# Performance work log

Hardware: AMD Instinct MI355X
Metric: run time of the kernel (lower is better)

Reference implementation:

```python
"""Hybrid diffusion / flow-matching backbone layer over latent tokens with a context prefix.

One trunk layer (DEPTH of them, stacked weights) = two adaLN-modulated residual sub-layers:
  1) parallel token-mixer branches with sigmoid-gated merge (Griffin-style):
     - branch A: multi-head latent attention (DeepSeek-V3 style low-rank q / kv, decoupled
       rotary key with 2-D axial rotary over the latent grid, QK-norm); latent queries attend
       in one softmax to all latent keys + all context keys, context queries attend to context keys.
     - branch B: FNet Fourier mixing: Re(FFT2 over (positions, group channels)) per channel group,
       context and latent as separate sequences, then a linear map.
     One combined input projection feeds both branches and their gates; one output projection.
  2) expert-choice routed SwiGLU mixture of experts (16 experts, capacity factor 2), each
     sample's latent tokens (and each sample's context tokens) routed as their own set.
Inputs:  x (BATCH, SEQ, D_MODEL), c (BATCH, D_MODEL), ctx (BATCH, CTX_LEN, D_MODEL), c_ctx (D_MODEL,)
Output:  latent stream (BATCH, SEQ, D_MODEL)
"""
import jax, jax.numpy as jnp
from jax import lax

D_MODEL = 1024
BATCH = 32
SEQ = 2048
DEPTH = 1

GRID_W = 64
CTX_LEN = 256
MLA_HEADS = 8
QK_NOPE = 64
QK_ROPE = 32
QK_DIM = QK_NOPE + QK_ROPE
V_DIM = 64
Q_LORA = 384
KV_LORA = 256
ROPE_THETA = 10000.0
Q_BLOCK = 128
F_GROUPS = 4
F_GROUP_DIM = 128
D_F = F_GROUPS * F_GROUP_DIM
OFF_Q = 0
OFF_KV = OFF_Q + Q_LORA
OFF_KPE = OFF_KV + KV_LORA
OFF_F = OFF_KPE + QK_ROPE
OFF_GA = OFF_F + D_F
OFF_GB = OFF_GA + D_MODEL
N_IN = OFF_GB + D_MODEL
N_EXPERTS = 16
D_EXPERT = 512
CAPACITY_FACTOR = 2
EPS = 1e-6


def _rms(x, g):
    xf = x.astype(jnp.float32)
    y = xf * lax.rsqrt(jnp.mean(xf * xf, axis=-1, keepdims=True) + EPS)
    return (y * g.astype(jnp.float32)).astype(x.dtype)


def _modulate(h, shift, scale):
    return h * (1.0 + scale) + shift


def _axial_tables(pos_row, pos_col, dtype):
    half = QK_ROPE // 2
    n_freq = half // 2
    inv_freq = 1.0 / (ROPE_THETA ** (jnp.arange(n_freq, dtype=jnp.float32) / n_freq))

    def tab(pos):
        ang = pos.astype(jnp.float32)[:, None] * inv_freq[None, :]
        ang = jnp.concatenate([ang, ang], axis=-1)[None, :, None, :]
        return jnp.cos(ang).astype(dtype), jnp.sin(ang).astype(dtype)

    cr, sr = tab(pos_row)
    cc, scol = tab(pos_col)
    return cr, sr, cc, scol


def _rope_axis(x, cos, sin):
    x1, x2 = jnp.split(x, 2, axis=-1)
    return x * cos + jnp.concatenate([-x2, x1], axis=-1) * sin


def _rope_2d(x, tabs):
    cr, sr, cc, scol = tabs
    xr, xc = jnp.split(x, 2, axis=-1)
    return jnp.concatenate([_rope_axis(xr, cr, sr), _rope_axis(xc, cc, scol)], axis=-1)


def _mla_qkv(p, q_a_g, kv_a_g, w_q_up, w_kv_up, q_g, k_g, tabs):
    """p: combined projection (B, T, N_IN). Returns q, k (B,T,H,QK_DIM), v (B,T,H,V_DIM)."""
    B, T, _ = p.shape
    cq = _rms(p[..., OFF_Q:OFF_KV], q_a_g)
    ckv = _rms(p[..., OFF_KV:OFF_KPE], kv_a_g)
    k_pe = p[..., OFF_KPE:OFF_F]
    q = (cq @ w_q_up).reshape(B, T, MLA_HEADS, QK_DIM)
    kv = (ckv @ w_kv_up).reshape(B, T, MLA_HEADS, QK_NOPE + V_DIM)
    k_nope, v = kv[..., :QK_NOPE], kv[..., QK_NOPE:]
    k = jnp.concatenate([k_nope, jnp.broadcast_to(k_pe[:, :, None, :], (B, T, MLA_HEADS, QK_ROPE))], axis=-1)
    q = _rms(q, q_g)
    k = _rms(k, k_g)
    if tabs is not None:
        q = jnp.concatenate([q[..., :QK_NOPE], _rope_2d(q[..., QK_NOPE:], tabs)], axis=-1)
        k = jnp.concatenate([k[..., :QK_NOPE], _rope_2d(k[..., QK_NOPE:], tabs)], axis=-1)
    return q, k, v


def _attend_dense(q, k, v):
    s = jnp.einsum('bqhd,bkhd->bhqk', q, k, preferred_element_type=jnp.float32) * (QK_DIM ** -0.5)
    pr = jax.nn.softmax(s, axis=-1).astype(v.dtype)
    return jnp.einsum('bhqk,bkhd->bqhd', pr, v)


def _attend_latent(q, k_lat, v_lat, k_ctx, v_ctx):
    """Latent queries: one softmax over all latent keys + all context keys, swept in query blocks."""
    B, T, H, _ = q.shape
    k_all = jnp.concatenate([k_lat, k_ctx], axis=1)
    v_all = jnp.concatenate([v_lat, v_ctx], axis=1)
    nb = T // Q_BLOCK
    qb = jnp.moveaxis(q.reshape(B, nb, Q_BLOCK, H, QK_DIM), 1, 0)
    o = lax.map(lambda qi: _attend_dense(qi, k_all, v_all), qb)
    return jnp.moveaxis(o, 0, 1).reshape(B, T, H * V_DIM)


def _fourier(f):
    """Re(FFT2) over (positions, channels) of each channel group; f (B, T, D_F)."""
    B, T, _ = f.shape
    fg = f.reshape(B, T, F_GROUPS, F_GROUP_DIM).astype(jnp.float32)
    y = jnp.fft.fft2(fg, axes=(1, 3), norm="ortho").real
    return y.reshape(B, T, D_F).astype(f.dtype)


def _expert_choice(h, w_r, w_g, w_u, w_d):
    """Each expert picks its top-C tokens of each sample's set; h (B, T, D)."""
    B, T, D = h.shape
    cap = (CAPACITY_FACTOR * T) // N_EXPERTS
    logits = jnp.einsum('btd,de->bte', h, w_r, preferred_element_type=jnp.float32)
    aff = jax.nn.softmax(logits, axis=-1)
    gate, idx = lax.top_k(jnp.swapaxes(aff, 1, 2), cap)
    xe = jax.vmap(lambda hb, ib: hb[ib])(h, idx)
    a = jnp.einsum('becd,edf->becf', xe, w_g)
    u = jnp.einsum('becd,edf->becf', xe, w_u)
    ye = jnp.einsum('becf,efd->becd', jax.nn.silu(a) * u, w_d) * gate[..., None].astype(h.dtype)
    return jax.vmap(lambda yb, ib: jnp.zeros((T, D), yb.dtype).at[ib.reshape(-1)].add(yb.reshape(-1, D)))(ye, idx)


def _merge(p, attn_o, four_o, w_o_attn, w_fourier, w_out):
    ga = jax.nn.sigmoid(p[..., OFF_GA:OFF_GB])
    gb = jax.nn.sigmoid(p[..., OFF_GB:N_IN])
    return (ga * (attn_o @ w_o_attn) + gb * (four_o @ w_fourier)) @ w_out


def setup_inputs(seed: int = 0) -> dict:
    key = jax.random.key(seed)
    ks = jax.random.split(key, 24)
    L, D = DEPTH, D_MODEL

    def nrm(k, shape, fan_in, mult=1.0):
        return jax.random.normal(k, shape, jnp.float32) * (mult * fan_in ** -0.5)

    def gain(k, shape):
        return 1.0 + 0.02 * jax.random.normal(k, shape, jnp.float32)

    return {
        "x": jax.random.normal(ks[0], (BATCH, SEQ, D), jnp.float32),
        "c": jax.random.normal(ks[1], (BATCH, D), jnp.float32),
        "ctx": jax.random.normal(ks[2], (BATCH, CTX_LEN, D), jnp.float32),
        "c_ctx": 0.5 * jax.random.normal(ks[3], (D,), jnp.float32),
        "w_mod": nrm(ks[4], (L, D, 6 * D), D, 0.5),
        "b_mod": 0.02 * jax.random.normal(ks[5], (L, 6 * D), jnp.float32),
        "norm1_g": gain(ks[6], (L, D)),
        "w_in": nrm(ks[7], (L, D, N_IN), D),
        "q_a_norm_g": gain(ks[8], (L, Q_LORA)),
        "kv_a_norm_g": gain(ks[9], (L, KV_LORA)),
        "w_q_up": nrm(ks[10], (L, Q_LORA, MLA_HEADS * QK_DIM), Q_LORA),
        "w_kv_up": nrm(ks[11], (L, KV_LORA, MLA_HEADS * (QK_NOPE + V_DIM)), KV_LORA),
        "q_norm_g": gain(ks[12], (L, QK_DIM)),
        "k_norm_g": gain(ks[13], (L, QK_DIM)),
        "w_o_attn": nrm(ks[14], (L, MLA_HEADS * V_DIM, D), MLA_HEADS * V_DIM),
        "w_fourier": nrm(ks[15], (L, D_F, D), D_F),
        "w_out": nrm(ks[16], (L, D, D), D),
        "norm2_g": gain(ks[17], (L, D)),
        "w_router": nrm(ks[18], (L, D, N_EXPERTS), D),
        "w_e_gate": nrm(ks[19], (L, N_EXPERTS, D, D_EXPERT), D),
        "w_e_up": nrm(ks[20], (L, N_EXPERTS, D, D_EXPERT), D),
        "w_e_down": nrm(ks[21], (L, N_EXPERTS, D_EXPERT, D), D_EXPERT),
    }


def reference(x, c, ctx, c_ctx, w_mod, b_mod, norm1_g, w_in, q_a_norm_g, kv_a_norm_g,
              w_q_up, w_kv_up, q_norm_g, k_norm_g, w_o_attn, w_fourier, w_out, norm2_g,
              w_router, w_e_gate, w_e_up, w_e_down):
    T = x.shape[1]
    rows = T // GRID_W
    pos_row = jnp.repeat(jnp.arange(rows, dtype=jnp.int32), GRID_W)
    pos_col = jnp.tile(jnp.arange(GRID_W, dtype=jnp.int32), rows)
    tabs = _axial_tables(pos_row, pos_col, x.dtype)
    s_lat = jax.nn.silu(c)
    s_ctx = jax.nn.silu(c_ctx)

    for l in range(DEPTH):
        last = l == DEPTH - 1
        mod_l = (s_lat @ w_mod[l] + b_mod[l])[:, None, :]
        mod_c = s_ctx @ w_mod[l] + b_mod[l]
        sh1, sc1, g1, sh2, sc2, g2 = jnp.split(mod_l, 6, axis=-1)
        csh1, csc1, cg1, csh2, csc2, cg2 = jnp.split(mod_c, 6, axis=-1)

        h = _modulate(_rms(x, norm1_g[l]), sh1, sc1)
        hc = _modulate(_rms(ctx, norm1_g[l]), csh1, csc1)
        p = h @ w_in[l]
        pc = hc @ w_in[l]
        mla_w = (q_a_norm_g[l], kv_a_norm_g[l], w_q_up[l], w_kv_up[l], q_norm_g[l], k_norm_g[l])
        q, k, v = _mla_qkv(p, *mla_w, tabs)
        qc, kc, vc = _mla_qkv(pc, *mla_w, None)
        attn_lat = _attend_latent(q, k, v, kc, vc)
        four_lat = _fourier(p[..., OFF_F:OFF_GA])
        x = x + g1 * _merge(p, attn_lat, four_lat, w_o_attn[l], w_fourier[l], w_out[l])

        if not last:
            B = ctx.shape[0]
            attn_ctx = _attend_dense(qc, kc, vc).reshape(B, CTX_LEN, MLA_HEADS * V_DIM)
            four_ctx = _fourier(pc[..., OFF_F:OFF_GA])
            ctx = ctx + cg1 * _merge(pc, attn_ctx, four_ctx, w_o_attn[l], w_fourier[l], w_out[l])

        moe_w = (w_router[l], w_e_gate[l], w_e_up[l], w_e_down[l])
        h2 = _modulate(_rms(x, norm2_g[l]), sh2, sc2)
        x = x + g2 * _expert_choice(h2, *moe_w)
        if not last:
            hc2 = _modulate(_rms(ctx, norm2_g[l]), csh2, csc2)
            ctx = ctx + cg2 * _expert_choice(hc2, *moe_w)
    return x
```

## Files before the change

kernel.hip:

```cpp
#include <hip/hip_runtime.h>
#include <hip/hip_cooperative_groups.h>
#include <cstdio>
#include <cstring>
#include <cstdint>
namespace cg = cooperative_groups;

#define DI __device__ __forceinline__
typedef unsigned short bf16_t;
typedef short bf16x8 __attribute__((ext_vector_type(8)));
typedef float f32x16 __attribute__((ext_vector_type(16)));
#define MFMA(a, b, c) __builtin_amdgcn_mfma_f32_32x32x16_bf16((a), (b), (c), 0, 0, 0)

constexpr int NB = 32, SEQ = 2048, DM = 1024, NT = NB * SEQ, CTXL = 256, NC = NB * CTXL;
constexpr int NH = 8, QKD = 96, VD = 64, QL = 384, KVL = 256, NKEY = SEQ + CTXL;
constexpr int N_IN = 3232, NINP = 3328;
constexpr int NE = 16, DE = 512, CAP = 256;
constexpr float EPS = 1e-6f;
constexpr int LDQKV = 672, LDCKV = 288;
constexpr int SMEM_BYTES = 73728;

struct TJob {
  const float* src; bf16_t* dst; const float* scale;
  int K, ldS, n_off, n_cnt, dst_row0, mode, batch, tiles_n, tile_start, pad0;
  long src_bstride, dst_bstride;
};
constexpr int NJOBS = 11;

struct Params {
  const float *x, *c, *ctx, *c_ctx, *w_mod, *b_mod, *norm1_g, *q_norm_g, *k_norm_g, *norm2_g, *w_router;
  float* out;
  bf16_t *WinT, *WqT, *WkvT, *WoT, *WfT, *WoutT, *WguT, *WdT, *chanT, *posM;
  float *ropeTab, *mod;
  bf16_t *h, *pqkv, *pckv, *pf, *pg, *Q, *K, *Vt, *attn_o, *ABt, *four_o, *m, *h2, *hmid;
  float *aff, *gate;
  int* idx;
  int* inv;
  bf16_t* Y;
  TJob jobs[NJOBS];
  int n_ttiles, pad1;
};

typedef float f32x2v __attribute__((ext_vector_type(2)));
typedef __bf16 bf16x2v __attribute__((ext_vector_type(2)));
DI unsigned pk_bf16(float lo, float hi) { f32x2v v = {lo, hi}; bf16x2v b = __builtin_convertvector(v, bf16x2v); return __builtin_bit_cast(unsigned, b); }
DI int tid_() { int t = threadIdx.x; asm volatile("" : "+v"(t)); return t; }
DI float bf_lo(unsigned u) { return __uint_as_float(u << 16); }
DI float bf_hi(unsigned u) { return __uint_as_float(u & 0xffff0000u); }
DI float bf2f(bf16_t b) { return __uint_as_float(((unsigned)b) << 16); }
DI bf16_t f2bf(float f) { return (bf16_t)(pk_bf16(f, 0.f) & 0xffffu); }
DI float sigmoidf_(float x) { return 1.f / (1.f + __expf(-x)); }
DI int crow(int i, int hh) { return (i & 3) + 8 * (i >> 2) + 4 * hh; }
DI float wave_sum(float v) {
#pragma unroll
  for (int o = 32; o >= 1; o >>= 1) v += __shfl_xor(v, o);
  return v;
}
DI f32x16 zero16() { f32x16 z;
#pragma unroll
  for (int i = 0; i < 16; ++i) z[i] = 0.f; return z; }

DI void wait_vm0() { asm volatile("s_waitcnt vmcnt(0)" ::: "memory"); }
DI void wait_lgkm0() { asm volatile("s_waitcnt lgkmcnt(0)" ::: "memory"); }
DI void bar_() { __builtin_amdgcn_s_barrier(); }
DI void lds_sync() { wait_lgkm0(); bar_(); }
#define GLDS(gp, lp) __builtin_amdgcn_global_load_lds((const unsigned*)(gp), (__attribute__((address_space(3))) unsigned*)(lp), 16, 0, 0)
#define SB_ __builtin_amdgcn_sched_barrier(0)
constexpr int EPI_OFF = 32768;

template <int TM, int TN, int WM, int WN, bool SUMSQ, class AF, class BF, class AFN, class BFN>
DI void gemm_core2(f32x16 (&acc)[TM][TN], AF arow, BF brow, int K, char* smem, float& sumsq, bool pre, bool hasNext, AFN arowN, BFN browN) {
  constexpr int RA = 32 * TM * WM, RB = 32 * TN * WN, NA = RA / 32, NBR = RB / 32;
  constexpr int LDR = 128;
  constexpr int STAGE = 32768;
  static_assert((RA + RB) * LDR <= STAGE, "stage");
  static_assert(NBR == 4 && (NA == 3 || NA == 4), "loader shape");
  const int t = tid_(), lane = t & 63, w = t >> 6, r = lane & 31, hh = lane >> 5;
  const int wm = w % WM, wn = w / WM;
  const int row0 = t >> 3;
  const int c = (t & 7) ^ ((row0 >> 1) & 7);
  const bf16_t* pa0 = arow(row0) + c * 8; const bf16_t* pa1 = arow(row0 + 32) + c * 8; const bf16_t* pa2 = arow(row0 + 64) + c * 8;
  const bf16_t* pa3 = (NA > 3) ? arow(row0 + 96) + c * 8 : pa2;
  const bf16_t* pb0 = brow(row0) + c * 8; const bf16_t* pb1 = brow(row0 + 32) + c * 8; const bf16_t* pb2 = brow(row0 + 64) + c * 8; const bf16_t* pb3 = brow(row0 + 96) + c * 8;
  if (!pre) {
    char* l_ = smem + t * 16; char* m_ = l_ + RA * LDR;
    GLDS(pa0, l_); GLDS(pa1, l_ + 4096); GLDS(pa2, l_ + 8192); if (NA > 3) GLDS(pa3, l_ + 12288);
    GLDS(pb0, m_); GLDS(pb1, m_ + 4096); GLDS(pb2, m_ + 8192); GLDS(pb3, m_ + 12288);
  }
  wait_vm0(); bar_();
  const int nk = K >> 6;
  const int sw = (r >> 1) & 7;
  const int aoff = (wm * TM * 32 + r) * LDR, boff = RA * LDR + (wn * TN * 32 + r) * LDR;
  auto compute = [&](const char* cur, char* nxt, bool issue, const bf16_t* q0, const bf16_t* q1, const bf16_t* q2, const bf16_t* q3,
                     const bf16_t* s0, const bf16_t* s1, const bf16_t* s2, const bf16_t* s3) {
    const char* As = cur + aoff;
    const char* Bs = cur + boff;
    char* l_ = nxt + t * 16; char* m_ = l_ + RA * LDR;
    bf16x8 a0[TM], b0[TN], a1[TM], b1[TN];
#define LOADF(A_, B_, ks) do { const int po_ = (((ks) * 2 + hh) ^ sw) * 16; \
      _Pragma("unroll") for (int tm = 0; tm < TM; ++tm) A_[tm] = *(const bf16x8*)(As + tm * 32 * LDR + po_); \
      _Pragma("unroll") for (int tn = 0; tn < TN; ++tn) B_[tn] = *(const bf16x8*)(Bs + tn * 32 * LDR + po_); } while (0)
#define MMF(A_, B_) do { if (SUMSQ) { uint4 u = __builtin_bit_cast(uint4, B_[0]); \
        float e0 = bf_lo(u.x), e1 = bf_hi(u.x), e2 = bf_lo(u.y), e3 = bf_hi(u.y), e4 = bf_lo(u.z), e5 = bf_hi(u.z), e6 = bf_lo(u.w), e7 = bf_hi(u.w); \
        sumsq += e0 * e0 + e1 * e1 + e2 * e2 + e3 * e3 + e4 * e4 + e5 * e5 + e6 * e6 + e7 * e7; } \
      _Pragma("unroll") for (int tm = 0; tm < TM; ++tm) _Pragma("unroll") for (int tn = 0; tn < TN; ++tn) acc[tm][tn] = MFMA(A_[tm], B_[tn], acc[tm][tn]); } while (0)
    LOADF(a0, b0, 0);
    LOADF(a1, b1, 1);
    SB_;
    if (issue) { GLDS(q0, l_); GLDS(q1, l_ + 4096); }
    SB_;
    __builtin_amdgcn_s_setprio(1);
    MMF(a0, b0);
    LOADF(a0, b0, 2);
    SB_;
    if (issue) { GLDS(q2, l_ + 8192); if (NA > 3) GLDS(q3, l_ + 12288); }
    SB_;
    MMF(a1, b1);
    LOADF(a1, b1, 3);
    SB_;
    if (issue) { GLDS(s0, m_); GLDS(s1, m_ + 4096); }
    SB_;
    MMF(a0, b0);
    SB_;
    if (issue) { GLDS(s2, m_ + 8192); GLDS(s3, m_ + 12288); }
    SB_;
    MMF(a1, b1);
    __builtin_amdgcn_s_setprio(0);
  };
  for (int kt = 0; kt < nk - 1; ++kt) {
    const int ko = (kt + 1) * 64;
    SB_;
    compute(smem + (kt & 1) * STAGE, smem + ((kt + 1) & 1) * STAGE, true, pa0 + ko, pa1 + ko, pa2 + ko, pa3 + ko, pb0 + ko, pb1 + ko, pb2 + ko, pb3 + ko);
    SB_;
    wait_vm0(); bar_();
  }
  {
    const bf16_t *q0 = pa0, *q1 = pa0, *q2 = pa0, *q3 = pa0, *s0 = pa0, *s1 = pa0, *s2 = pa0, *s3 = pa0;
    if (hasNext) {
      q0 = arowN(row0) + c * 8; q1 = arowN(row0 + 32) + c * 8; q2 = arowN(row0 + 64) + c * 8; q3 = (NA > 3) ? arowN(row0 + 96) + c * 8 : q2;
      s0 = browN(row0) + c * 8; s1 = browN(row0 + 32) + c * 8; s2 = browN(row0 + 64) + c * 8; s3 = browN(row0 + 96) + c * 8;
    }
    SB_;
    compute(smem + ((nk - 1) & 1) * STAGE, smem, hasNext, q0, q1, q2, q3, s0, s1, s2, s3);
    SB_;
    lds_sync();
  }
}
template <int TM, int TN, int WM, int WN, bool SUMSQ, class AF, class BF>
DI void gemm_core(f32x16 (&acc)[TM][TN], AF arow, BF brow, int K, char* smem, float& sumsq) {
  gemm_core2<TM, TN, WM, WN, SUMSQ>(acc, arow, brow, K, smem, sumsq, false, false, arow, brow);
}

constexpr int LDT = 272;
template <class F>
DI void stage_tile(const f32x16 (&acc)[2][2], char* tile, F f) {
  const int t = tid_(), lane = t & 63, w = t >> 6, r = lane & 31, hh = lane >> 5;
  const int wm = w & 1, wn = w >> 1;
#pragma unroll
  for (int tm = 0; tm < 2; ++tm)
#pragma unroll
    for (int tn = 0; tn < 2; ++tn) {
      char* d = tile + (wn * 64 + tn * 32 + r) * LDT + (wm * 64 + tm * 32 + 4 * hh) * 2;
#pragma unroll
      for (int q = 0; q < 4; ++q) {
        uint2 o; o.x = pk_bf16(f(acc[tm][tn][4 * q]), f(acc[tm][tn][4 * q + 1])); o.y = pk_bf16(f(acc[tm][tn][4 * q + 2]), f(acc[tm][tn][4 * q + 3]));
        *(uint2*)(d + 16 * q) = o;
      }
    }
}
template <class RF>
DI void copy_tile(const char* tile, RF dst, int nch) {
  const int t = tid_(), ch = t & 15, r0 = t >> 4;
  if (ch < nch) {
#pragma unroll
    for (int i = 0; i < 8; ++i) {
      const int row = r0 + 16 * i;
      const uint4 v = *(const uint4*)(tile + row * LDT + ch * 16);
      *(uint4*)(dst(row) + ch * 8) = v;
    }
  }
}

DI void transpose_tile(const TJob& j, int tile, char* smem) {
  const int t = tid_();
  const int tpb = (j.K >> 6) * j.tiles_n;
  const int bi = tile / tpb, rem = tile % tpb;
  const int kt = rem / j.tiles_n, ntile = rem % j.tiles_n;
  const int k0 = kt * 64, n0 = ntile * 64;
  const float* src = j.src + (size_t)bi * j.src_bstride;
  bf16_t* dst = j.dst + (size_t)bi * j.dst_bstride;
  bf16_t* T = (bf16_t*)smem;
  const int nn = t & 63, kq = t >> 6;
  const bool nvalid = (n0 + nn) < j.n_cnt;
  __syncthreads();
#pragma unroll 4
  for (int i = 0; i < 16; ++i) {
    const int kk = kq + 4 * i;
    float v = 0.f;
    if (nvalid) {
      v = src[(size_t)(k0 + kk) * j.ldS + j.n_off + n0 + nn];
      if (j.scale) v *= j.scale[k0 + kk];
    }
    T[nn * 66 + kk] = f2bf(v);
  }
  __syncthreads();
  const int n = t >> 2, part = t & 3;
  if (n0 + n < j.n_cnt) {
    const unsigned* tp = (const unsigned*)(T + n * 66 + part * 16);
    uint4 o0, o1;
    o0.x = tp[0]; o0.y = tp[1]; o0.z = tp[2]; o0.w = tp[3];
    o1.x = tp[4]; o1.y = tp[5]; o1.z = tp[6]; o1.w = tp[7];
    const int f = n0 + n;
    int drow;
    if (j.mode == 0) drow = j.dst_row0 + f;
    else drow = (f >> 6) * 128 + ((f & 63) >> 5) * 64 + (j.mode == 2 ? 32 : 0) + (f & 31);
    uint4* dp = (uint4*)(dst + (size_t)drow * j.K + k0 + part * 16);
    dp[0] = o0; dp[1] = o1;
  }
}

DI void mod_item(const Params& p, int it, char* smem) {
  const int t = tid_(), cgi = t & 15, kg = t >> 4;
  const int j0 = it * 16;
  float* Ssm = (float*)smem;
  float* red = (float*)(smem + 33 * 128 * 4);
  float acc[33];
#pragma unroll
  for (int r = 0; r < 33; ++r) acc[r] = 0.f;
#pragma unroll 1
  for (int kc = 0; kc < 8; ++kc) {
    __syncthreads();
    for (int idx = t; idx < 33 * 128; idx += 256) {
      const int r = idx >> 7, kk = idx & 127;
      float v = (r < 32) ? p.c[r * DM + kc * 128 + kk] : p.c_ctx[kc * 128 + kk];
      Ssm[idx] = v * sigmoidf_(v);
    }
    __syncthreads();
#pragma unroll 1
    for (int kk = 0; kk < 8; kk += 4) {
      const int k = kc * 128 + kg * 8 + kk;
      const float w0 = p.w_mod[(size_t)(k + 0) * 6144 + j0 + cgi];
      const float w1 = p.w_mod[(size_t)(k + 1) * 6144 + j0 + cgi];
      const float w2 = p.w_mod[(size_t)(k + 2) * 6144 + j0 + cgi];
      const float w3 = p.w_mod[(size_t)(k + 3) * 6144 + j0 + cgi];
#pragma unroll
      for (int r = 0; r < 33; ++r) {
        const float4 s = *(const float4*)(Ssm + r * 128 + kg * 8 + kk);
        acc[r] += s.x * w0 + s.y * w1 + s.z * w2 + s.w * w3;
      }
    }
  }
  __syncthreads();
#pragma unroll
  for (int r = 0; r < 33; ++r) red[(kg * 33 + r) * 16 + cgi] = acc[r];
  __syncthreads();
  for (int idx = t; idx < 33 * 16; idx += 256) {
    const int r = idx >> 4, cc = idx & 15;
    float s = 0.f;
#pragma unroll
    for (int g = 0; g < 16; ++g) s += red[(g * 33 + r) * 16 + cc];
    p.mod[r * 6144 + j0 + cc] = s + p.b_mod[j0 + cc];
  }
}

DI void phase0(const Params& p, char* smem) {
  const int t = tid_();
  const int nMod = 384;
  const int nPos = 288;
  const int nMisc = 3;
  const int nT = p.n_ttiles;
  const int total = nMod + nT + nPos + nMisc;
  float* ctab = (float*)(smem + 65536 - 8192 - 1024);
  for (int j = t; j < 2048; j += 256) ctab[j] = cospif((float)j * (1.f / 1024.f));
  __syncthreads();
  for (int it = blockIdx.x; it < total; it += gridDim.x) {
    if (it < nMod) { mod_item(p, it, smem); continue; }
    int u = it - nMod;
    if (u < nT) {
      int jb = 0;
#pragma unroll 1
      for (int q = 1; q < NJOBS; ++q) if (u >= p.jobs[q].tile_start) jb = q;
      transpose_tile(p.jobs[jb], u - p.jobs[jb].tile_start, smem);
      continue;
    }
    u -= nT;
    if (u < nPos) {
      for (int e = t; e < 8 * 256; e += 256) {
        const int R = u * 8 + (e >> 8), c8 = (e & 255) * 8;
        const int part = R >= 1152 ? 1 : 0, k = R - part * 1152;
        float v[8];
#pragma unroll
        for (int q = 0; q < 8; ++q) {
          const int tt = c8 + q;
          v[q] = (k > 1024) ? 0.f : (part ? ctab[(k * tt - 512) & 2047] : ctab[(k * tt) & 2047]);
        }
        uint4 o; o.x = pk_bf16(v[0], v[1]); o.y = pk_bf16(v[2], v[3]); o.z = pk_bf16(v[4], v[5]); o.w = pk_bf16(v[6], v[7]);
        *(uint4*)(p.posM + (size_t)R * 2048 + c8) = o;
      }
      continue;
    }
    u -= nPos;
    if (u == 0) {
      for (int e = t; e < 256 * 128; e += 256) {
        const int m2 = e >> 7, cc = e & 127, mm = m2 & 127;
        float v = (m2 < 128) ? ctab[(mm * cc * 16) & 2047] : ctab[(mm * cc * 16 - 512) & 2047];
        p.chanT[e] = f2bf(v);
      }
    } else if (u == 1) {
      for (int e = t; e < 64 * 8; e += 256) {
        const int pos = e >> 3, jf = e & 7;
        const float inv = 1.0f / powf(10000.0f, (float)jf / 8.0f);
        const float ang = (float)pos * inv;
        p.ropeTab[e * 2 + 0] = cosf(ang);
        p.ropeTab[e * 2 + 1] = sinf(ang);
      }
    } else {
      uint4 z; z.x = z.y = z.z = z.w = 0u;
      uint4* dp = (uint4*)(p.WinT + (size_t)N_IN * DM);
      for (int e = t; e < (NINP - N_IN) * DM / 8; e += 256) dp[e] = z;
    }
  }
}

DI void phase1(const Params& p) {
  const int t_ = tid_(); const int lane = t_ & 63, w = t_ >> 6;
  const int gw = blockIdx.x * 4 + w, nw = gridDim.x * 4;
  for (int R0 = gw; R0 < NT + NC; R0 += 2 * nw) {
    const int R1 = R0 + nw; const bool has1 = R1 < NT + NC;
    const float* src0 = (R0 < NT) ? p.x + (size_t)R0 * DM : p.ctx + (size_t)(R0 - NT) * DM;
    const float* src1 = has1 ? ((R1 < NT) ? p.x + (size_t)R1 * DM : p.ctx + (size_t)(R1 - NT) * DM) : src0;
    const float* md0 = p.mod + ((R0 < NT) ? (R0 >> 11) : 32) * 6144;
    const float* md1 = p.mod + ((has1 && R1 < NT) ? (R1 >> 11) : 32) * 6144;
    float4 v0[4], v1[4]; float s0 = 0.f, s1 = 0.f;
#pragma unroll
    for (int i = 0; i < 4; ++i) { v0[i] = *(const float4*)(src0 + lane * 4 + 256 * i); v1[i] = *(const float4*)(src1 + lane * 4 + 256 * i); }
#pragma unroll
    for (int i = 0; i < 4; ++i) { s0 += v0[i].x * v0[i].x + v0[i].y * v0[i].y + v0[i].z * v0[i].z + v0[i].w * v0[i].w; s1 += v1[i].x * v1[i].x + v1[i].y * v1[i].y + v1[i].z * v1[i].z + v1[i].w * v1[i].w; }
    s0 = wave_sum(s0); s1 = wave_sum(s1);
    const float r0 = rsqrtf(s0 * (1.f / DM) + EPS), r1 = rsqrtf(s1 * (1.f / DM) + EPS);
#pragma unroll
    for (int i = 0; i < 4; ++i) {
      const int d = lane * 4 + 256 * i;
      const float4 g = *(const float4*)(p.norm1_g + d);
      {
        const float4 sh = *(const float4*)(md0 + d), sc = *(const float4*)(md0 + 1024 + d);
        uint2 o; o.x = pk_bf16(v0[i].x * r0 * g.x * (1.f + sc.x) + sh.x, v0[i].y * r0 * g.y * (1.f + sc.y) + sh.y);
        o.y = pk_bf16(v0[i].z * r0 * g.z * (1.f + sc.z) + sh.z, v0[i].w * r0 * g.w * (1.f + sc.w) + sh.w);
        *(uint2*)(p.h + (size_t)R0 * DM + d) = o;
      }
      if (has1) {
        const float4 sh = *(const float4*)(md1 + d), sc = *(const float4*)(md1 + 1024 + d);
        uint2 o; o.x = pk_bf16(v1[i].x * r1 * g.x * (1.f + sc.x) + sh.x, v1[i].y * r1 * g.y * (1.f + sc.y) + sh.y);
        o.y = pk_bf16(v1[i].z * r1 * g.z * (1.f + sc.z) + sh.z, v1[i].w * r1 * g.w * (1.f + sc.w) + sh.w);
        *(uint2*)(p.h + (size_t)R1 * DM + d) = o;
      }
    }
  }
}

DI void phase2(const Params& p, char* smem) {
  const int xcd = blockIdx.x & 7, jl = blockIdx.x >> 3, nl = gridDim.x >> 3;
  auto decode = [&](int L, int& tokTile, int& ft) {
    if (L < 1664) { const int tg = L / 208, rem = L % 208; ft = rem >> 3; tokTile = xcd * 64 + tg * 8 + (rem & 7); }
    else { const int u = L - 1664; tokTile = 512 + xcd * 8 + u / 3; const int q = u % 3; ft = (q == 2) ? 25 : 3 + q; }
  };
  bool pre = false;
  for (int L = jl; L < 1664 + 24; L += nl) {
    int tokTile, ft, tokTileN = 0, ftN = 0;
    decode(L, tokTile, ft);
    const bool lat = L < 1664;
    const int Ln = L + nl; const bool hasNext = Ln < 1664 + 24;
    if (hasNext) decode(Ln, tokTileN, ftN);
    f32x16 acc[2][2];
#pragma unroll
    for (int a = 0; a < 2; ++a)
#pragma unroll
      for (int b = 0; b < 2; ++b) acc[a][b] = zero16();
    const bf16_t* Ab = p.WinT + (size_t)ft * 128 * DM;
    const bf16_t* Bb = p.h + (size_t)tokTile * 128 * DM;
    const bf16_t* AbN = p.WinT + (size_t)ftN * 128 * DM;
    const bf16_t* BbN = p.h + (size_t)tokTileN * 128 * DM;
    float dummy = 0.f;
    gemm_core2<2, 2, 2, 2, false>(acc, [&](int row) { return Ab + (size_t)row * DM; }, [&](int row) { return Bb + (size_t)row * DM; }, DM, smem, dummy,
                                  pre, hasNext, [&](int row) { return AbN + (size_t)row * DM; }, [&](int row) { return BbN + (size_t)row * DM; });
    pre = hasNext;
    {
      bf16_t* base; int ld, nch = 16; bool sg = false;
      const int tok0 = tokTile * 128;
      if (lat) {
        if (ft < 5) { base = p.pqkv + (size_t)tok0 * LDQKV + ft * 128; ld = LDQKV; }
        else if (ft < 9) { base = p.pf + (size_t)tok0 * 512 + (ft - 5) * 128; ld = 512; }
        else if (ft < 25) { base = p.pg + (size_t)tok0 * 2048 + (ft - 9) * 128; ld = 2048; sg = true; }
        else { base = p.pqkv + (size_t)tok0 * LDQKV + 640; ld = LDQKV; nch = 4; }
      } else {
        const int ct0 = tok0 - NT;
        if (ft < 5) { base = p.pckv + (size_t)ct0 * LDCKV + (ft - 3) * 128; ld = LDCKV; }
        else { base = p.pckv + (size_t)ct0 * LDCKV + 256; ld = LDCKV; nch = 4; }
      }
      char* tile = smem + EPI_OFF;
      if (sg) stage_tile(acc, tile, [](float v) { return sigmoidf_(v); });
      else stage_tile(acc, tile, [](float v) { return v; });
      lds_sync();
      copy_tile(tile, [&](int row) { return base + (size_t)row * ld; }, nch);
    }
  }
}

DI void rope_pair(float& x1, float& x2, const float* tab) { const float c = tab[0], s = tab[1]; const float a = x1 * c - x2 * s, b = x2 * c + x1 * s; x1 = a; x2 = b; }

DI void phase3(const Params& p, char* smem) {
  const int t = tid_(), lane = t & 63, w = t >> 6, r = lane & 31, hh = lane >> 5;
  const int nKV = 576, nQ = 512, nCh = 512;
  const int xcd = blockIdx.x & 7, jl = blockIdx.x >> 3, nl = gridDim.x >> 3;
  for (int it = jl; it < nKV + nQ + nCh; it += nl) {
    if (it < nKV) {
      const int tl_ = it >> 3, hd = it & 7;
      const bool lat = tl_ < 64;
      const int tokTile = lat ? xcd * 64 + tl_ : 512 + xcd * 8 + (tl_ - 64);
      const bf16_t* Bb; int ldb; const bf16_t* kpeb;
      int b, key0;
      if (lat) { Bb = p.pqkv + (size_t)tokTile * 128 * LDQKV + QL; ldb = LDQKV; kpeb = p.pqkv + (size_t)tokTile * 128 * LDQKV + 640; b = tokTile >> 4; key0 = (tokTile & 15) * 128; }
      else { const int ct = tokTile - 512; Bb = p.pckv + (size_t)ct * 128 * LDCKV; ldb = LDCKV; kpeb = Bb + 256; b = ct >> 1; key0 = SEQ + (ct & 1) * 128; }
      const bf16_t* Ab = p.WkvT + (size_t)hd * 128 * KVL;
      f32x16 acc[4][1];
#pragma unroll
      for (int a = 0; a < 4; ++a) acc[a][0] = zero16();
      float sumsq = 0.f;
      gemm_core<4, 1, 1, 4, true>(acc, [&](int row) { return Ab + (size_t)row * KVL; }, [&](int row) { return Bb + (size_t)row * ldb; }, KVL, smem, sumsq);
      sumsq += __shfl_xor(sumsq, 32);
      const float ra = rsqrtf(sumsq * (1.f / KVL) + EPS);
      const int tl = w * 32 + r;
      const int key = key0 + tl;
      float kp[16];
#pragma unroll
      for (int q = 0; q < 4; ++q) {
        const uint2 u = *(const uint2*)(kpeb + (size_t)tl * ldb + 8 * q + 4 * hh);
        kp[4 * q + 0] = bf_lo(u.x); kp[4 * q + 1] = bf_hi(u.x); kp[4 * q + 2] = bf_lo(u.y); kp[4 * q + 3] = bf_hi(u.y);
      }
      float ss = 0.f;
#pragma unroll
      for (int tm = 0; tm < 4; ++tm)
#pragma unroll
        for (int i = 0; i < 16; ++i) { const float v = acc[tm][0][i] * ra; acc[tm][0][i] = v; if (tm < 2) ss += v * v; }
#pragma unroll
      for (int i = 0; i < 16; ++i) ss += kp[i] * kp[i];
      ss += __shfl_xor(ss, 32);
      const float rk = rsqrtf(ss * (1.f / QKD) + EPS);
#pragma unroll
      for (int i = 0; i < 16; ++i) kp[i] *= rk * p.k_norm_g[64 + crow(i, hh)];
      if (lat) {
        const int pos = key;
        const float* tr = p.ropeTab + ((pos >> 6) * 8 + 4 * hh) * 2;
        const float* tc = p.ropeTab + ((pos & 63) * 8 + 4 * hh) * 2;
#pragma unroll
        for (int i = 0; i < 4; ++i) { rope_pair(kp[i], kp[i + 4], tr + 2 * i); rope_pair(kp[8 + i], kp[12 + i], tc + 2 * i); }
      }
      {
        char* kt_ = smem; char* vt_ = smem + 128 * 208;
        char* kd = kt_ + tl * 208;
#pragma unroll
        for (int tm = 0; tm < 2; ++tm)
#pragma unroll
          for (int q = 0; q < 4; ++q) {
            const int f = tm * 32 + 8 * q + 4 * hh;
            const float4 g = *(const float4*)(p.k_norm_g + f);
            uint2 o; o.x = pk_bf16(acc[tm][0][4 * q] * rk * g.x, acc[tm][0][4 * q + 1] * rk * g.y); o.y = pk_bf16(acc[tm][0][4 * q + 2] * rk * g.z, acc[tm][0][4 * q + 3] * rk * g.w);
            *(uint2*)(kd + f * 2) = o;
          }
#pragma unroll
        for (int q = 0; q < 4; ++q) {
          uint2 o; o.x = pk_bf16(kp[4 * q], kp[4 * q + 1]); o.y = pk_bf16(kp[4 * q + 2], kp[4 * q + 3]);
          *(uint2*)(kd + (64 + 8 * q + 4 * hh) * 2) = o;
        }
#pragma unroll
        for (int tm = 2; tm < 4; ++tm)
#pragma unroll
          for (int i = 0; i < 16; ++i) *(bf16_t*)(vt_ + ((tm - 2) * 32 + crow(i, hh)) * 272 + tl * 2) = f2bf(acc[tm][0][i]);
        __syncthreads();
        bf16_t* Kg = p.K + ((size_t)(b * NH + hd) * NKEY + key0) * QKD;
#pragma unroll
        for (int i = 0; i < 6; ++i) {
          const int id = t + 256 * i, row = id / 12, ch = id % 12;
          *(uint4*)(Kg + row * QKD + ch * 8) = *(const uint4*)(kt_ + row * 208 + ch * 16);
        }
        bf16_t* Vg = p.Vt + (size_t)(b * NH + hd) * VD * NKEY + key0;
#pragma unroll
        for (int i = 0; i < 4; ++i) {
          const int row = (t >> 4) + 16 * i, ch = t & 15;
          *(uint4*)(Vg + (size_t)row * NKEY + ch * 8) = *(const uint4*)(vt_ + row * 272 + ch * 16);
        }
        __syncthreads();
      }
    } else if (it < nKV + nQ) {
      const int u = it - nKV;
      const int tokTile = xcd * 64 + (u >> 3), hd = u & 7;
      const bf16_t* Bb = p.pqkv + (size_t)tokTile * 128 * LDQKV;
      const bf16_t* Ab = p.WqT + (size_t)hd * QKD * QL;
      f32x16 acc[3][1];
#pragma unroll
      for (int a = 0; a < 3; ++a) acc[a][0] = zero16();
      float sumsq = 0.f;
      gemm_core<3, 1, 1, 4, true>(acc, [&](int row) { return Ab + (size_t)row * QL; }, [&](int row) { return Bb + (size_t)row * LDQKV; }, QL, smem, sumsq);
      sumsq += __shfl_xor(sumsq, 32);
      const float ra = rsqrtf(sumsq * (1.f / QL) + EPS);
      const int tl = w * 32 + r;
      const int b = tokTile >> 4, pos = (tokTile & 15) * 128 + tl;
      float ss = 0.f;
#pragma unroll
      for (int tm = 0; tm < 3; ++tm)
#pragma unroll
        for (int i = 0; i < 16; ++i) { const float v = acc[tm][0][i] * ra; acc[tm][0][i] = v; ss += v * v; }
      ss += __shfl_xor(ss, 32);
      const float rh = rsqrtf(ss * (1.f / QKD) + EPS);
#pragma unroll
      for (int tm = 0; tm < 3; ++tm)
#pragma unroll
        for (int q = 0; q < 4; ++q) {
          const float4 g = *(const float4*)(p.q_norm_g + tm * 32 + 8 * q + 4 * hh);
          acc[tm][0][4 * q] *= rh * g.x; acc[tm][0][4 * q + 1] *= rh * g.y; acc[tm][0][4 * q + 2] *= rh * g.z; acc[tm][0][4 * q + 3] *= rh * g.w;
        }
      {
        const float* tr = p.ropeTab + ((pos >> 6) * 8 + 4 * hh) * 2;
        const float* tc = p.ropeTab + ((pos & 63) * 8 + 4 * hh) * 2;
#pragma unroll
        for (int i = 0; i < 4; ++i) {
          float a0 = acc[2][0][i], a1 = acc[2][0][i + 4], c0 = acc[2][0][8 + i], c1 = acc[2][0][12 + i];
          rope_pair(a0, a1, tr + 2 * i); rope_pair(c0, c1, tc + 2 * i);
          acc[2][0][i] = a0; acc[2][0][i + 4] = a1; acc[2][0][8 + i] = c0; acc[2][0][12 + i] = c1;
        }
      }
      const float qs = 0.10206207261596575f * 1.4426950408889634f;
      {
        char* qd = smem + tl * 208;
#pragma unroll
        for (int tm = 0; tm < 3; ++tm)
#pragma unroll
          for (int q = 0; q < 4; ++q) {
            uint2 o; o.x = pk_bf16(acc[tm][0][4 * q] * qs, acc[tm][0][4 * q + 1] * qs); o.y = pk_bf16(acc[tm][0][4 * q + 2] * qs, acc[tm][0][4 * q + 3] * qs);
            *(uint2*)(qd + (tm * 32 + 8 * q + 4 * hh) * 2) = o;
          }
        __syncthreads();
        bf16_t* Qg = p.Q + ((size_t)(b * NH + hd) * SEQ + (tokTile & 15) * 128) * QKD;
#pragma unroll
        for (int i = 0; i < 6; ++i) {
          const int id = t + 256 * i, row = id / 12, ch = id % 12;
          *(uint4*)(Qg + row * QKD + ch * 8) = *(const uint4*)(smem + row * 208 + ch * 16);
        }
        __syncthreads();
      }
    } else {
      const int u = it - nKV - nQ;
      const int ft = u & 1, tt = (u >> 1) & 15, g = (u >> 5) & 3, b = xcd * 4 + (u >> 7);
      const int wm = w & 1, wn = w >> 1;
      const bf16_t* Ab = p.chanT + (size_t)ft * 128 * 128;
      const bf16_t* Bb = p.pf + (size_t)(b * SEQ + tt * 128) * 512 + g * 128;
      f32x16 acc[2][2];
#pragma unroll
      for (int a = 0; a < 2; ++a)
#pragma unroll
        for (int c = 0; c < 2; ++c) acc[a][c] = zero16();
      float dummy = 0.f;
      gemm_core<2, 2, 2, 2, false>(acc, [&](int row) { return Bb + (size_t)row * 512; }, [&](int row) { return Ab + (size_t)row * 128; }, 128, smem, dummy);
      stage_tile(acc, smem, [](float v) { return v; });
      __syncthreads();
      bf16_t* dst0 = p.ABt + ((size_t)(b * 512 + g * 128)) * 4096 + ft * 2048 + tt * 128;
      copy_tile(smem, [&](int row) { return dst0 + (size_t)row * 4096; }, 16);
      __syncthreads();
    }
  }
}

DI void attn_item(const Params& p, int it, char* smem) {
  const int t = tid_(), lane = t & 63, w = t >> 6, r = lane & 31, hh = lane >> 5;
  const int qt = it & 15, bh = it >> 4;
  constexpr int KROW = 208, VROW = 136, KBYTES = 64 * KROW, STAGE = KBYTES + 64 * VROW;
  const bf16_t* Kb = p.K + (size_t)bh * NKEY * QKD;
  const bf16_t* Vb = p.Vt + (size_t)bh * VD * NKEY;
  const int qpos = qt * 128 + w * 32 + r;
  const bf16_t* Qp = p.Q + ((size_t)bh * SEQ + qpos) * QKD + hh * 8;
  bf16x8 qf[6];
#pragma unroll
  for (int c = 0; c < 6; ++c) qf[c] = *(const bf16x8*)(Qp + c * 16);
  f32x16 o[2]; o[0] = zero16(); o[1] = zero16();
  float mrun = -INFINITY, lrun = 0.f;
  const int kid0 = t, kid1 = t + 256, kid2 = t + 512;
  const int kgo0 = (kid0 / 12) * QKD + (kid0 % 12) * 8, kgo1 = (kid1 / 12) * QKD + (kid1 % 12) * 8, kgo2 = (kid2 / 12) * QKD + (kid2 % 12) * 8;
  const int klo0 = (kid0 / 12) * KROW + (kid0 % 12) * 16, klo1 = (kid1 / 12) * KROW + (kid1 % 12) * 16, klo2 = (kid2 / 12) * KROW + (kid2 % 12) * 16;
  const int vid0 = t, vid1 = t + 256;
  const int vgo0 = (vid0 >> 3) * NKEY + (vid0 & 7) * 8, vgo1 = (vid1 >> 3) * NKEY + (vid1 & 7) * 8;
  const int vlo0 = KBYTES + (vid0 >> 3) * VROW + (vid0 & 7) * 16, vlo1 = KBYTES + (vid1 >> 3) * VROW + (vid1 & 7) * 16;
  uint4 rk0, rk1, rk2, rv0, rv1;
  rk0 = *(const uint4*)(Kb + kgo0); rk1 = *(const uint4*)(Kb + kgo1); rk2 = *(const uint4*)(Kb + kgo2);
  rv0 = *(const uint4*)(Vb + vgo0); rv1 = *(const uint4*)(Vb + vgo1);
  __builtin_amdgcn_sched_barrier(0);
#define ATT_STORE(base) do { \
    *(uint4*)((base) + klo0) = rk0; *(uint4*)((base) + klo1) = rk1; *(uint4*)((base) + klo2) = rk2; \
    { uint2* d = (uint2*)((base) + vlo0); d[0] = make_uint2(rv0.x, rv0.y); d[1] = make_uint2(rv0.z, rv0.w); } \
    { uint2* d = (uint2*)((base) + vlo1); d[0] = make_uint2(rv1.x, rv1.y); d[1] = make_uint2(rv1.z, rv1.w); } } while (0)
  ATT_STORE(smem);
  __syncthreads();
  constexpr int NKT = NKEY / 64;
  for (int kt = 0; kt < NKT; ++kt) {
    const char* cur = smem + (kt & 1) * STAGE;
    const bool more = kt + 1 < NKT;
    if (more) {
      const bf16_t* kn = Kb + (size_t)(kt + 1) * 64 * QKD; const bf16_t* vn = Vb + (kt + 1) * 64;
      rk0 = *(const uint4*)(kn + kgo0); rk1 = *(const uint4*)(kn + kgo1); rk2 = *(const uint4*)(kn + kgo2);
      rv0 = *(const uint4*)(vn + vgo0); rv1 = *(const uint4*)(vn + vgo1);
    }
    __builtin_amdgcn_sched_barrier(0);
    f32x16 s[2];
#pragma unroll
    for (int t2 = 0; t2 < 2; ++t2) {
      s[t2] = zero16();
      const char* kp = cur + (t2 * 32 + r) * KROW + hh * 16;
#pragma unroll
      for (int c = 0; c < 6; ++c) { const bf16x8 kf = *(const bf16x8*)(kp + c * 32); s[t2] = MFMA(kf, qf[c], s[t2]); }
    }
    __builtin_amdgcn_sched_barrier(0);
    float mx = s[0][0];
#pragma unroll
    for (int i = 0; i < 16; ++i) { mx = fmaxf(mx, s[0][i]); mx = fmaxf(mx, s[1][i]); }
    mx = fmaxf(mx, __shfl_xor(mx, 32));
    const float mnew = fmaxf(mrun, mx);
    const float alpha = __builtin_amdgcn_exp2f(mrun - mnew);
    mrun = mnew;
    float ls = 0.f;
#pragma unroll
    for (int t2 = 0; t2 < 2; ++t2)
#pragma unroll
      for (int i = 0; i < 16; ++i) { const float e = __builtin_amdgcn_exp2f(s[t2][i] - mnew); s[t2][i] = e; ls += e; }
    lrun = lrun * alpha + ls;
#pragma unroll
    for (int i = 0; i < 16; ++i) { o[0][i] *= alpha; o[1][i] *= alpha; }
    __builtin_amdgcn_sched_barrier(0);
#pragma unroll
    for (int t2 = 0; t2 < 2; ++t2)
#pragma unroll
      for (int s2 = 0; s2 < 2; ++s2) {
        uint4 pu;
        pu.x = pk_bf16(s[t2][8 * s2 + 0], s[t2][8 * s2 + 1]); pu.y = pk_bf16(s[t2][8 * s2 + 2], s[t2][8 * s2 + 3]);
        pu.z = pk_bf16(s[t2][8 * s2 + 4], s[t2][8 * s2 + 5]); pu.w = pk_bf16(s[t2][8 * s2 + 6], s[t2][8 * s2 + 7]);
        const bf16x8 pb = __builtin_bit_cast(bf16x8, pu);
#pragma unroll
        for (int vt = 0; vt < 2; ++vt) {
          const char* vp = cur + KBYTES + (vt * 32 + r) * VROW + (t2 * 32 + 16 * s2 + 4 * hh) * 2;
          const uint2 lo = *(const uint2*)(vp), hi = *(const uint2*)(vp + 16);
          uint4 vu; vu.x = lo.x; vu.y = lo.y; vu.z = hi.x; vu.w = hi.y;
          o[vt] = MFMA(__builtin_bit_cast(bf16x8, vu), pb, o[vt]);
        }
      }
    __builtin_amdgcn_sched_barrier(0);
    if (more) { char* nxt = smem + ((kt + 1) & 1) * STAGE; ATT_STORE(nxt); }
    __syncthreads();
  }
  lrun += __shfl_xor(lrun, 32);
  const float inv = 1.f / lrun;
  const int b = bh >> 3, hd = bh & 7;
  bf16_t* od = p.attn_o + (size_t)(b * SEQ + qpos) * 512 + hd * 64;
#pragma unroll
  for (int vt = 0; vt < 2; ++vt)
#pragma unroll
    for (int q = 0; q < 4; ++q) {
      uint2 ou; ou.x = pk_bf16(o[vt][4 * q] * inv, o[vt][4 * q + 1] * inv); ou.y = pk_bf16(o[vt][4 * q + 2] * inv, o[vt][4 * q + 3] * inv);
      *(uint2*)(od + vt * 32 + 8 * q + 4 * hh) = ou;
    }
}

DI void phase4(const Params& p, char* smem) {
  const int t = tid_(), lane = t & 63, w = t >> 6, r = lane & 31, hh = lane >> 5;
  const int nDft = 144, nAtt = 512;
  const int xcd = blockIdx.x & 7, jl = blockIdx.x >> 3, nl = gridDim.x >> 3;
  bool dftPre = false;
  for (int it = jl; it < nDft + nAtt; it += nl) {
    if (it < nDft) {
      const int bl = it / 36, rem = it % 36, ct = rem / 9, kt = rem % 9, b = xcd * 4 + bl;
      const int wm = w & 1, wn = w >> 1;
      const bf16_t* Ab = p.ABt + (size_t)(b * 512 + ct * 128) * 4096;
      const bf16_t* Cb = p.posM + (size_t)kt * 128 * 2048;
      const bf16_t* Sb = p.posM + (size_t)(1152 + kt * 128) * 2048;
      f32x16 acc1[2][2], acc2[2][2];
#pragma unroll
      for (int a = 0; a < 2; ++a)
#pragma unroll
        for (int c = 0; c < 2; ++c) { acc1[a][c] = zero16(); acc2[a][c] = zero16(); }
      float dummy = 0.f;
      const int itn = it + nl; const bool hasNext = itn < nDft;
      const int remn = itn % 36, ctn = remn / 9, ktn = remn % 9, bn = xcd * 4 + itn / 36;
      const bf16_t* AbN = p.ABt + (size_t)(bn * 512 + ctn * 128) * 4096;
      const bf16_t* CbN = p.posM + (size_t)ktn * 128 * 2048;
      gemm_core2<2, 2, 2, 2, false>(acc1, [&](int row) { return Ab + (size_t)row * 4096; }, [&](int row) { return Cb + (size_t)row * 2048; }, 2048, smem, dummy,
                                    dftPre, true, [&](int row) { return Ab + (size_t)row * 4096 + 2048; }, [&](int row) { return Sb + (size_t)row * 2048; });
      gemm_core2<2, 2, 2, 2, false>(acc2, [&](int row) { return Ab + (size_t)row * 4096 + 2048; }, [&](int row) { return Sb + (size_t)row * 2048; }, 2048, smem, dummy,
                                    true, hasNext, [&](int row) { return AbN + (size_t)row * 4096; }, [&](int row) { return CbN + (size_t)row * 2048; });
      dftPre = hasNext;
      const float sc = 1.f / 512.f;
#pragma unroll
      for (int tm = 0; tm < 2; ++tm)
#pragma unroll
        for (int tn = 0; tn < 2; ++tn) {
          const int kpos = kt * 128 + wn * 64 + tn * 32 + r;
          const int moff = ct * 128 + wm * 64 + tm * 32 + 4 * hh;
          if (kpos <= 1024) {
            bf16_t* d = p.four_o + (size_t)(b * SEQ + kpos) * 512 + moff;
#pragma unroll
            for (int q = 0; q < 4; ++q) {
              uint2 ou; ou.x = pk_bf16((acc1[tm][tn][4 * q] - acc2[tm][tn][4 * q]) * sc, (acc1[tm][tn][4 * q + 1] - acc2[tm][tn][4 * q + 1]) * sc);
              ou.y = pk_bf16((acc1[tm][tn][4 * q + 2] - acc2[tm][tn][4 * q + 2]) * sc, (acc1[tm][tn][4 * q + 3] - acc2[tm][tn][4 * q + 3]) * sc);
              *(uint2*)(d + 8 * q) = ou;
            }
          }
          if (kpos >= 1 && kpos <= 1023) {
            bf16_t* d = p.four_o + (size_t)(b * SEQ + 2048 - kpos) * 512 + moff;
#pragma unroll
            for (int q = 0; q < 4; ++q) {
              uint2 ou; ou.x = pk_bf16((acc1[tm][tn][4 * q] + acc2[tm][tn][4 * q]) * sc, (acc1[tm][tn][4 * q + 1] + acc2[tm][tn][4 * q + 1]) * sc);
              ou.y = pk_bf16((acc1[tm][tn][4 * q + 2] + acc2[tm][tn][4 * q + 2]) * sc, (acc1[tm][tn][4 * q + 3] + acc2[tm][tn][4 * q + 3]) * sc);
              *(uint2*)(d + 8 * q) = ou;
            }
          }
        }
    } else {
      attn_item(p, xcd * 512 + (it - nDft), smem);
    }
  }
}

DI void phase5(const Params& p, char* smem) {
  const int t = tid_(), lane = t & 63, w = t >> 6, r = lane & 31, hh = lane >> 5;
  const int wm = w & 1, wn = w >> 1;
  const int xcd = blockIdx.x & 7, jl = blockIdx.x >> 3, nl = gridDim.x >> 3;
  for (int L = jl; L < 512; L += nl) {
    const int tokTile = xcd * 64 + (L >> 6) * 8 + (L & 7), nt = (L >> 3) & 7;
    f32x16 acc1[2][2], acc2[2][2];
#pragma unroll
    for (int a = 0; a < 2; ++a)
#pragma unroll
      for (int c = 0; c < 2; ++c) { acc1[a][c] = zero16(); acc2[a][c] = zero16(); }
    float dummy = 0.f;
    {
      const bf16_t* Ab = p.WoT + (size_t)nt * 128 * 512; const bf16_t* Bb = p.attn_o + (size_t)tokTile * 128 * 512;
      gemm_core<2, 2, 2, 2, false>(acc1, [&](int row) { return Ab + (size_t)row * 512; }, [&](int row) { return Bb + (size_t)row * 512; }, 512, smem, dummy);
    }
    {
      const bf16_t* Ab = p.WfT + (size_t)nt * 128 * 512; const bf16_t* Bb = p.four_o + (size_t)tokTile * 128 * 512;
      gemm_core<2, 2, 2, 2, false>(acc2, [&](int row) { return Ab + (size_t)row * 512; }, [&](int row) { return Bb + (size_t)row * 512; }, 512, smem, dummy);
    }
    {
      char* t1 = smem; char* t2 = smem + 128 * LDT;
      stage_tile(acc1, t1, [](float v) { return v; });
      stage_tile(acc2, t2, [](float v) { return v; });
      __syncthreads();
      const int ch = t & 15, r0 = t >> 4;
#pragma unroll
      for (int i = 0; i < 8; ++i) {
        const int row = r0 + 16 * i;
        const size_t tok = (size_t)tokTile * 128 + row;
        const uint4 u1 = *(const uint4*)(t1 + row * LDT + ch * 16), u2 = *(const uint4*)(t2 + row * LDT + ch * 16);
        const uint4 ga = *(const uint4*)(p.pg + tok * 2048 + nt * 128 + ch * 8), gb = *(const uint4*)(p.pg + tok * 2048 + 1024 + nt * 128 + ch * 8);
        uint4 o;
        o.x = pk_bf16(bf_lo(ga.x) * bf_lo(u1.x) + bf_lo(gb.x) * bf_lo(u2.x), bf_hi(ga.x) * bf_hi(u1.x) + bf_hi(gb.x) * bf_hi(u2.x));
        o.y = pk_bf16(bf_lo(ga.y) * bf_lo(u1.y) + bf_lo(gb.y) * bf_lo(u2.y), bf_hi(ga.y) * bf_hi(u1.y) + bf_hi(gb.y) * bf_hi(u2.y));
        o.z = pk_bf16(bf_lo(ga.z) * bf_lo(u1.z) + bf_lo(gb.z) * bf_lo(u2.z), bf_hi(ga.z) * bf_hi(u1.z) + bf_hi(gb.z) * bf_hi(u2.z));
        o.w = pk_bf16(bf_lo(ga.w) * bf_lo(u1.w) + bf_lo(gb.w) * bf_lo(u2.w), bf_hi(ga.w) * bf_hi(u1.w) + bf_hi(gb.w) * bf_hi(u2.w));
        *(uint4*)(p.m + tok * DM + nt * 128 + ch * 8) = o;
      }
      __syncthreads();
    }
  }
}

DI void phase6(const Params& p, char* smem) {
  const int t = tid_(), lane = t & 63, w = t >> 6, r = lane & 31, hh = lane >> 5;
  const int wm = w & 1, wn = w >> 1;
  const int xcd = blockIdx.x & 7, jl = blockIdx.x >> 3, nl = gridDim.x >> 3;
  for (int L = jl; L < 512; L += nl) {
    const int tokTile = xcd * 64 + (L >> 6) * 8 + (L & 7), nt = (L >> 3) & 7;
    f32x16 acc[2][2];
#pragma unroll
    for (int a = 0; a < 2; ++a)
#pragma unroll
      for (int c = 0; c < 2; ++c) acc[a][c] = zero16();
    float dummy = 0.f;
    const bf16_t* Wb = p.WoutT + (size_t)nt * 128 * DM; const bf16_t* Mb = p.m + (size_t)tokTile * 128 * DM;
    gemm_core<2, 2, 2, 2, false>(acc, [&](int row) { return Wb + (size_t)row * DM; }, [&](int row) { return Mb + (size_t)row * DM; }, DM, smem, dummy);
#pragma unroll
    for (int tm = 0; tm < 2; ++tm)
#pragma unroll
      for (int tn = 0; tn < 2; ++tn) {
        char* d = smem + (wn * 64 + tn * 32 + r) * 528 + (wm * 64 + tm * 32 + 4 * hh) * 4;
#pragma unroll
        for (int q = 0; q < 4; ++q) *(float4*)(d + 32 * q) = make_float4(acc[tm][tn][4 * q], acc[tm][tn][4 * q + 1], acc[tm][tn][4 * q + 2], acc[tm][tn][4 * q + 3]);
      }
    __syncthreads();
    {
      const int ch = t & 31, r0 = t >> 5;
      const float4 g = *(const float4*)(p.mod + (tokTile >> 4) * 6144 + 2048 + nt * 128 + ch * 4);
#pragma unroll 4
      for (int i = 0; i < 16; ++i) {
        const int row = r0 + 8 * i;
        const float4 a = *(const float4*)(smem + row * 528 + ch * 16);
        const size_t o = ((size_t)tokTile * 128 + row) * DM + nt * 128 + ch * 4;
        const float4 xv = *(const float4*)(p.x + o);
        *(float4*)(p.out + o) = make_float4(xv.x + g.x * a.x, xv.y + g.y * a.y, xv.z + g.z * a.z, xv.w + g.w * a.w);
      }
    }
    __syncthreads();
  }
}

DI void phase7(const Params& p, char* smem) {
  const int t = tid_(), lane = t & 63, w = t >> 6;
  float* wr = (float*)smem;
  for (int idx = t; idx < DM * NE; idx += 256) { const int d = idx >> 4, e = idx & 15; wr[e * DM + d] = p.w_router[idx]; }
  __syncthreads();
  const int gw = blockIdx.x * 4 + w, nw = gridDim.x * 4;
  for (int R = gw; R < NT; R += nw) {
    asm volatile("" ::: "memory");
    const float* src = p.out + (size_t)R * DM;
    const int b = R >> 11;
    const float* md = p.mod + b * 6144;
    float4 v[4]; float ss = 0.f;
#pragma unroll
    for (int i = 0; i < 4; ++i) { v[i] = *(const float4*)(src + lane * 4 + 256 * i); ss += v[i].x * v[i].x + v[i].y * v[i].y + v[i].z * v[i].z + v[i].w * v[i].w; }
    ss = wave_sum(ss);
    const float rr = rsqrtf(ss * (1.f / DM) + EPS);
#pragma unroll
    for (int i = 0; i < 4; ++i) {
      const int d = lane * 4 + 256 * i;
      const float4 g = *(const float4*)(p.norm2_g + d);
      const float4 sh = *(const float4*)(md + 3072 + d);
      const float4 sc = *(const float4*)(md + 4096 + d);
      v[i].x = v[i].x * rr * g.x * (1.f + sc.x) + sh.x;
      v[i].y = v[i].y * rr * g.y * (1.f + sc.y) + sh.y;
      v[i].z = v[i].z * rr * g.z * (1.f + sc.z) + sh.z;
      v[i].w = v[i].w * rr * g.w * (1.f + sc.w) + sh.w;
      uint2 o; o.x = pk_bf16(v[i].x, v[i].y); o.y = pk_bf16(v[i].z, v[i].w);
      *(uint2*)(p.h2 + (size_t)R * DM + d) = o;
    }
    float a[16];
#pragma unroll
    for (int e = 0; e < 16; ++e) {
      float s = 0.f;
#pragma unroll
      for (int i = 0; i < 4; ++i) { const float4 wv = *(const float4*)(wr + e * DM + lane * 4 + 256 * i); s += v[i].x * wv.x + v[i].y * wv.y + v[i].z * wv.z + v[i].w * wv.w; }
      a[e] = s;
      if ((e & 3) == 3) __builtin_amdgcn_sched_barrier(0);
    }
    float a8[8], a4[4], a2[2], a1;
    {
      const bool up = lane & 32;
#pragma unroll
      for (int j = 0; j < 8; ++j) { const float send = up ? a[j] : a[j + 8]; const float keep = up ? a[j + 8] : a[j]; a8[j] = keep + __shfl_xor(send, 32); }
    }
    {
      const bool up = lane & 16;
#pragma unroll
      for (int j = 0; j < 4; ++j) { const float send = up ? a8[j] : a8[j + 4]; const float keep = up ? a8[j + 4] : a8[j]; a4[j] = keep + __shfl_xor(send, 16); }
    }
    {
      const bool up = lane & 8;
#pragma unroll
      for (int j = 0; j < 2; ++j) { const float send = up ? a4[j] : a4[j + 2]; const float keep = up ? a4[j + 2] : a4[j]; a2[j] = keep + __shfl_xor(send, 8); }
    }
    {
      const bool up = lane & 4;
      const float send = up ? a2[0] : a2[1]; const float keep = up ? a2[1] : a2[0]; a1 = keep + __shfl_xor(send, 4);
    }
    a1 += __shfl_xor(a1, 2);
    a1 += __shfl_xor(a1, 1);
    float mx = a1;
#pragma unroll
    for (int o = 4; o <= 32; o <<= 1) mx = fmaxf(mx, __shfl_xor(mx, o));
    const float ex = __expf(a1 - mx);
    float sm = ex;
#pragma unroll
    for (int o = 4; o <= 32; o <<= 1) sm += __shfl_xor(sm, o);
    if ((lane & 3) == 0) {
      const int e = (lane >> 2) & 15;
      p.aff[((size_t)(b * NE + e)) * SEQ + (R & 2047)] = ex / sm;
    }
  }
}

DI void phase8(const Params& p) {
  const int t_ = tid_(); const int lane = t_ & 63, w = t_ >> 6;
  const int gw = blockIdx.x * 4 + w, nw = gridDim.x * 4;
  for (int pr = gw; pr < NB * NE; pr += nw) {
    const float* a = p.aff + (size_t)pr * SEQ;
    unsigned u[32];
#pragma unroll
    for (int q = 0; q < 32; ++q) u[q] = __float_as_uint(a[q * 64 + lane]);
    unsigned thr = 0;
    for (int bit = 30; bit >= 0; --bit) {
      const unsigned cand = thr | (1u << bit);
      int cnt = 0;
#pragma unroll
      for (int q = 0; q < 32; ++q) cnt += __popcll(__ballot(u[q] >= cand));
      if (cnt >= CAP) thr = cand;
    }
    int ngt = 0;
#pragma unroll
    for (int q = 0; q < 32; ++q) ngt += __popcll(__ballot(u[q] > thr));
    int cgt = 0, ceq = 0;
    int* io = p.idx + pr * CAP; float* go = p.gate + pr * CAP;
    int* iv = p.inv + (size_t)pr * SEQ;
#pragma unroll
    for (int q = 0; q < 32; ++q) {
      const bool gt = u[q] > thr, eq = u[q] == thr;
      const unsigned long long mg = __ballot(gt), me = __ballot(eq);
      const unsigned long long below = (1ull << lane) - 1ull;
      int myslot = -1;
      if (gt) { const int s = cgt + __popcll(mg & below); io[s] = q * 64 + lane; go[s] = __uint_as_float(u[q]); myslot = s; }
      if (eq) { const int s = ngt + ceq + __popcll(me & below); if (s < CAP) { io[s] = q * 64 + lane; go[s] = __uint_as_float(u[q]); myslot = s; } }
      iv[q * 64 + lane] = myslot;
      cgt += __popcll(mg); ceq += __popcll(me);
    }
  }
}

DI void phase9(const Params& p, char* smem) {
  const int t = tid_(), lane = t & 63, w = t >> 6, r = lane & 31, hh = lane >> 5;
  const int wm = w & 1, wn = w >> 1;
  const int xcd = blockIdx.x & 7, jl = blockIdx.x >> 3, nl = gridDim.x >> 3;
  for (int L = jl; L < 1024; L += nl) {
    const int e = xcd * 2 + (L >> 9), rem = L & 511, ft = (rem >> 3) & 7, st = rem & 1, b = (rem >> 6) * 4 + ((rem & 7) >> 1);
    const int be = b * NE + e;
    const bf16_t* Ab = p.WguT + ((size_t)e * 1024 + ft * 128) * DM;
    const int* ib = p.idx + be * CAP + st * 128;
    const bf16_t* hb = p.h2 + (size_t)b * SEQ * DM;
    f32x16 acc[2][2];
#pragma unroll
    for (int a = 0; a < 2; ++a)
#pragma unroll
      for (int c = 0; c < 2; ++c) acc[a][c] = zero16();
    float dummy = 0.f;
    gemm_core<2, 2, 2, 2, false>(acc, [&](int row) { return Ab + (size_t)row * DM; }, [&](int row) { return hb + (size_t)ib[row] * DM; }, DM, smem, dummy);
    {
#pragma unroll
      for (int tn = 0; tn < 2; ++tn) {
        char* d = smem + (wn * 64 + tn * 32 + r) * 144 + (wm * 32 + 4 * hh) * 2;
#pragma unroll
        for (int q = 0; q < 4; ++q) {
          float v[4];
#pragma unroll
          for (int j = 0; j < 4; ++j) { const float g = acc[0][tn][4 * q + j], uu = acc[1][tn][4 * q + j]; v[j] = g * sigmoidf_(g) * uu; }
          uint2 ou; ou.x = pk_bf16(v[0], v[1]); ou.y = pk_bf16(v[2], v[3]);
          *(uint2*)(d + 16 * q) = ou;
        }
      }
      __syncthreads();
      const int ch = t & 7, r0 = t >> 3;
#pragma unroll
      for (int i = 0; i < 4; ++i) {
        const int row = r0 + 32 * i;
        const uint4 v = *(const uint4*)(smem + row * 144 + ch * 16);
        *(uint4*)(p.hmid + ((size_t)be * CAP + st * 128 + row) * DE + ft * 64 + ch * 8) = v;
      }
      __syncthreads();
    }
  }
}

DI void phase10(const Params& p, char* smem) {
  const int t = tid_(), lane = t & 63, w = t >> 6, r = lane & 31, hh = lane >> 5;
  const int wm = w & 1, wn = w >> 1;
  const int xcd = blockIdx.x & 7, jl = blockIdx.x >> 3, nl = gridDim.x >> 3;
  for (int L = jl; L < 1024; L += nl) {
    const int e = xcd * 2 + (L >> 9), rem = L & 511, nt = (rem >> 3) & 7, st = rem & 1, b = (rem >> 6) * 4 + ((rem & 7) >> 1);
    const int be = b * NE + e;
    const bf16_t* Hb = p.hmid + ((size_t)be * CAP + st * 128) * DE;
    const bf16_t* Wb = p.WdT + ((size_t)e * DM + nt * 128) * DE;
    f32x16 acc[2][2];
#pragma unroll
    for (int a = 0; a < 2; ++a)
#pragma unroll
      for (int c = 0; c < 2; ++c) acc[a][c] = zero16();
    float dummy = 0.f;
    gemm_core<2, 2, 2, 2, false>(acc, [&](int row) { return Wb + (size_t)row * DE; }, [&](int row) { return Hb + (size_t)row * DE; }, DE, smem, dummy);
    stage_tile(acc, smem, [](float v) { return v; });
    __syncthreads();
    bf16_t* yb = p.Y + ((size_t)be * CAP + st * 128) * DM + nt * 128;
    copy_tile(smem, [&](int row) { return yb + (size_t)row * DM; }, 16);
    __syncthreads();
  }
}

DI void phase11(const Params& p) {
  const int t_ = tid_(); const int lane = t_ & 63, w = t_ >> 6;
  const int gw = blockIdx.x * 4 + w, nw = gridDim.x * 4;
  for (int R = gw; R < NT; R += nw) {
    const int b = R >> 11, tq = R & 2047;
    const int myslot = (lane < NE) ? p.inv[((size_t)(b * NE + lane)) * SEQ + tq] : -1;
    unsigned long long mask = __ballot(myslot >= 0);
    if (mask == 0ull) continue;
    float4 a[4];
#pragma unroll
    for (int i = 0; i < 4; ++i) a[i] = make_float4(0.f, 0.f, 0.f, 0.f);
    while (mask) {
      const int e = __ffsll((long long)mask) - 1; mask &= mask - 1ull;
      const int slot = __shfl(myslot, e);
      const float g = p.gate[(b * NE + e) * CAP + slot];
      const bf16_t* y = p.Y + ((size_t)(b * NE + e) * CAP + slot) * DM + lane * 4;
#pragma unroll
      for (int i = 0; i < 4; ++i) {
        const uint2 u = *(const uint2*)(y + 256 * i);
        a[i].x += g * bf_lo(u.x); a[i].y += g * bf_hi(u.x); a[i].z += g * bf_lo(u.y); a[i].w += g * bf_hi(u.y);
      }
    }
    const float* g2 = p.mod + b * 6144 + 5120;
    float* o = p.out + (size_t)R * DM;
#pragma unroll
    for (int i = 0; i < 4; ++i) {
      const int d = lane * 4 + 256 * i;
      const float4 gv = *(const float4*)(g2 + d);
      float4 xv = *(float4*)(o + d);
      xv.x += gv.x * a[i].x; xv.y += gv.y * a[i].y; xv.z += gv.z * a[i].z; xv.w += gv.w * a[i].w;
      *(float4*)(o + d) = xv;
    }
  }
}

__global__ void __launch_bounds__(256, 2) mega_kernel(Params p) {
  cg::grid_group grid = cg::this_grid();
  __shared__ __attribute__((aligned(16))) char smem[SMEM_BYTES];
#ifndef REPMASK
#define REPMASK 0
#endif
#define RUNPH(k, call) for (int rep_ = 0; rep_ < (((REPMASK) >> (k)) & 1) + 1; ++rep_) { call; grid.sync(); }
  RUNPH(0, phase0(p, smem))
  RUNPH(1, phase1(p))
  RUNPH(2, phase2(p, smem))
  RUNPH(3, phase3(p, smem))
  RUNPH(4, phase4(p, smem))
  RUNPH(5, phase5(p, smem))
  RUNPH(6, phase6(p, smem))
  RUNPH(7, phase7(p, smem))
  RUNPH(8, phase8(p))
  RUNPH(9, phase9(p, smem))
  phase10(p, smem);
  grid.sync();
  phase11(p);
}

static inline size_t align_up(size_t v, size_t a) { return (v + a - 1) / a * a; }

extern "C" void kernel_launch(void* const* d_in, const int* in_sizes, int n_in,
                              void* d_out, int out_size, void* d_ws, size_t ws_size,
                              hipStream_t stream) {
  static int grid_blocks = 0;
  if (!grid_blocks) {
    int dev = 0, cus = 0, per_cu = 0;
    (void)hipGetDevice(&dev);
    (void)hipDeviceGetAttribute(&cus, hipDeviceAttributeMultiprocessorCount, dev);
    (void)hipOccupancyMaxActiveBlocksPerMultiprocessor(&per_cu, mega_kernel, 256, 0);
    if (per_cu > 2) per_cu = 2;
    if (per_cu < 1) per_cu = 1;
    grid_blocks = (cus * per_cu) & ~7;
    if (grid_blocks < 8) grid_blocks = 8;
  }
  Params p;
  memset(&p, 0, sizeof(p));
  const float* x = (const float*)d_in[0];
  p.x = x; p.c = (const float*)d_in[1]; p.ctx = (const float*)d_in[2]; p.c_ctx = (const float*)d_in[3];
  p.w_mod = (const float*)d_in[4]; p.b_mod = (const float*)d_in[5]; p.norm1_g = (const float*)d_in[6];
  const float* w_in = (const float*)d_in[7];
  const float* q_a_g = (const float*)d_in[8];
  const float* kv_a_g = (const float*)d_in[9];
  const float* w_q_up = (const float*)d_in[10];
  const float* w_kv_up = (const float*)d_in[11];
  p.q_norm_g = (const float*)d_in[12]; p.k_norm_g = (const float*)d_in[13];
  const float* w_o_attn = (const float*)d_in[14];
  const float* w_fourier = (const float*)d_in[15];
  const float* w_out = (const float*)d_in[16];
  p.norm2_g = (const float*)d_in[17]; p.w_router = (const float*)d_in[18];
  const float* w_e_gate = (const float*)d_in[19];
  const float* w_e_up = (const float*)d_in[20];
  const float* w_e_down = (const float*)d_in[21];
  p.out = (float*)d_out;

  char* base = (char*)d_ws; size_t off = 0;
  auto alloc = [&](size_t bytes) { char* q = base + off; off = align_up(off + bytes, 256); return q; };
  p.WinT = (bf16_t*)alloc((size_t)NINP * DM * 2);
  p.WqT = (bf16_t*)alloc((size_t)768 * QL * 2);
  p.WkvT = (bf16_t*)alloc((size_t)1024 * KVL * 2);
  p.WoT = (bf16_t*)alloc((size_t)DM * 512 * 2);
  p.WfT = (bf16_t*)alloc((size_t)DM * 512 * 2);
  p.WoutT = (bf16_t*)alloc((size_t)DM * DM * 2);
  p.WguT = (bf16_t*)alloc((size_t)NE * 1024 * DM * 2);
  p.WdT = (bf16_t*)alloc((size_t)NE * DM * DE * 2);
  p.chanT = (bf16_t*)alloc((size_t)256 * 128 * 2);
  p.posM = (bf16_t*)alloc((size_t)2 * 1152 * 2048 * 2);
  p.ropeTab = (float*)alloc(64 * 8 * 2 * 4);
  p.mod = (float*)alloc(33 * 6144 * 4);
  p.aff = (float*)alloc((size_t)NB * NE * SEQ * 4);
  p.gate = (float*)alloc((size_t)NB * NE * CAP * 4);
  p.idx = (int*)alloc((size_t)NB * NE * CAP * 4);
  p.inv = (int*)alloc((size_t)NB * NE * SEQ * 4);
  p.pckv = (bf16_t*)alloc((size_t)NC * LDCKV * 2);
  char* regA = alloc((size_t)(NT + NC) * DM * 2);
  p.h = (bf16_t*)regA; p.ABt = (bf16_t*)regA; p.h2 = (bf16_t*)regA;
  char* regB1 = alloc((size_t)NT * LDQKV * 2);
  p.pqkv = (bf16_t*)regB1; p.attn_o = (bf16_t*)regB1;
  char* regB2 = alloc((size_t)NT * 512 * 2);
  p.pf = (bf16_t*)regB2; p.four_o = (bf16_t*)regB2;
  p.pg = (bf16_t*)alloc((size_t)NT * 2048 * 2);
  p.Y = p.pg;
  const size_t szQ = (size_t)NB * NH * SEQ * QKD * 2, szK = (size_t)NB * NH * NKEY * QKD * 2, szV = (size_t)NB * NH * VD * NKEY * 2;
  char* regC = alloc(szQ + szK + szV + 1024);
  p.Q = (bf16_t*)regC; p.K = (bf16_t*)(regC + align_up(szQ, 256)); p.Vt = (bf16_t*)(regC + align_up(szQ, 256) + align_up(szK, 256));
  p.m = (bf16_t*)regC; p.hmid = (bf16_t*)(regC + (size_t)NT * DM * 2);
  if (off > ws_size) { fprintf(stderr, "workspace too small: need %zu have %zu\n", off, ws_size); return; }

  int ts = 0;
  auto job = [&](int i, const float* src, bf16_t* dst, const float* scale, int K, int ldS, int n_off, int n_cnt, int dst_row0, int mode, int batch, long sbs, long dbs) {
    TJob& j = p.jobs[i];
    j.src = src; j.dst = dst; j.scale = scale; j.K = K; j.ldS = ldS; j.n_off = n_off; j.n_cnt = n_cnt; j.dst_row0 = dst_row0; j.mode = mode; j.batch = batch;
    j.tiles_n = (n_cnt + 63) / 64; j.tile_start = ts; j.src_bstride = sbs; j.dst_bstride = dbs;
    ts += batch * (K / 64) * j.tiles_n;
  };
  job(0, w_e_gate, p.WguT, nullptr, DM, DE, 0, DE, 0, 1, NE, (long)DM * DE, (long)1024 * DM);
  job(1, w_e_up, p.WguT, nullptr, DM, DE, 0, DE, 0, 2, NE, (long)DM * DE, (long)1024 * DM);
  job(2, w_e_down, p.WdT, nullptr, DE, DM, 0, DM, 0, 0, NE, (long)DE * DM, (long)DM * DE);
  job(3, w_in, p.WinT, nullptr, DM, N_IN, 0, 640, 0, 0, 1, 0, 0);
  job(4, w_in, p.WinT, nullptr, DM, N_IN, 672, 2560, 640, 0, 1, 0, 0);
  job(5, w_in, p.WinT, nullptr, DM, N_IN, 640, 32, 3200, 0, 1, 0, 0);
  job(6, w_q_up, p.WqT, q_a_g, QL, 768, 0, 768, 0, 0, 1, 0, 0);
  job(7, w_kv_up, p.WkvT, kv_a_g, KVL, 1024, 0, 1024, 0, 0, 1, 0, 0);
  job(8, w_o_attn, p.WoT, nullptr, 512, DM, 0, DM, 0, 0, 1, 0, 0);
  job(9, w_fourier, p.WfT, nullptr, 512, DM, 0, DM, 0, 0, 1, 0, 0);
  job(10, w_out, p.WoutT, nullptr, DM, DM, 0, DM, 0, 0, 1, 0, 0);
  p.n_ttiles = ts;

  void* args[] = {&p};
  hipError_t e = hipLaunchCooperativeKernel((void*)mega_kernel, dim3(grid_blocks), dim3(256), args, 0, stream);
  if (e != hipSuccess) fprintf(stderr, "cooperative launch failed: %s (grid %d)\n", hipGetErrorString(e), grid_blocks);
}
```

Measured before the change: 3.857 ms.

## Move mega-kernel to 512-thread blocks with 256x256 GEMM tiles

Reworks the cooperative mega-kernel so each block runs 8 waves (512 threads) with one block per CU and 144 KB of LDS. The shared GEMM core becomes a generic 8-wave routine using 256-row A/B tiles, and the input-projection, expert and down-projection phases are retiled to match. Weight-transpose layouts, the pre-transposed Win column order and the epilogue copy helpers are changed to fit the new tiles. The aim is more data reuse per LDS stage and fewer tile iterations. In exchange it gives up cross-tile prefetch of the next tile's first stage, halves the resident block count per CU, and enlarges LDS and register pressure.

```diff
diff --git a/kernel.hip b/kernel.hip
--- a/kernel.hip
+++ b/kernel.hip
@@ -17,14 +17,15 @@
 constexpr int NE = 16, DE = 512, CAP = 256;
 constexpr float EPS = 1e-6f;
 constexpr int LDQKV = 672, LDCKV = 288;
-constexpr int SMEM_BYTES = 73728;
+constexpr int NTH = 512, NWV = 8;
+constexpr int SMEM_BYTES = 147456;
 
 struct TJob {
   const float* src; bf16_t* dst; const float* scale;
   int K, ldS, n_off, n_cnt, dst_row0, mode, batch, tiles_n, tile_start, pad0;
   long src_bstride, dst_bstride;
 };
-constexpr int NJOBS = 11;
+constexpr int NJOBS = 10;
 
 struct Params {
   const float *x, *c, *ctx, *c_ctx, *w_mod, *b_mod, *norm1_g, *q_norm_g, *k_norm_g, *norm2_g, *w_router;
@@ -46,7 +47,6 @@
 DI int tid_() { int t = threadIdx.x; asm volatile("" : "+v"(t)); return t; }
 DI float bf_lo(unsigned u) { return __uint_as_float(u << 16); }
 DI float bf_hi(unsigned u) { return __uint_as_float(u & 0xffff0000u); }
-DI float bf2f(bf16_t b) { return __uint_as_float(((unsigned)b) << 16); }
 DI bf16_t f2bf(float f) { return (bf16_t)(pk_bf16(f, 0.f) & 0xffffu); }
 DI float sigmoidf_(float x) { return 1.f / (1.f + __expf(-x)); }
 DI int crow(int i, int hh) { return (i & 3) + 8 * (i >> 2) + 4 * hh; }
@@ -58,40 +58,44 @@
 DI f32x16 zero16() { f32x16 z;
 #pragma unroll
   for (int i = 0; i < 16; ++i) z[i] = 0.f; return z; }
-
 DI void wait_vm0() { asm volatile("s_waitcnt vmcnt(0)" ::: "memory"); }
 DI void wait_lgkm0() { asm volatile("s_waitcnt lgkmcnt(0)" ::: "memory"); }
 DI void bar_() { __builtin_amdgcn_s_barrier(); }
 DI void lds_sync() { wait_lgkm0(); bar_(); }
 #define GLDS(gp, lp) __builtin_amdgcn_global_load_lds((const unsigned*)(gp), (__attribute__((address_space(3))) unsigned*)(lp), 16, 0, 0)
 #define SB_ __builtin_amdgcn_sched_barrier(0)
-constexpr int EPI_OFF = 32768;
-
-template <int TM, int TN, int WM, int WN, bool SUMSQ, class AF, class BF, class AFN, class BFN>
-DI void gemm_core2(f32x16 (&acc)[TM][TN], AF arow, BF brow, int K, char* smem, float& sumsq, bool pre, bool hasNext, AFN arowN, BFN browN) {
-  constexpr int RA = 32 * TM * WM, RB = 32 * TN * WN, NA = RA / 32, NBR = RB / 32;
-  constexpr int LDR = 128;
-  constexpr int STAGE = 32768;
-  static_assert((RA + RB) * LDR <= STAGE, "stage");
-  static_assert(NBR == 4 && (NA == 3 || NA == 4), "loader shape");
+
+template <int TM, int TN, int WM, int WN, bool SUMSQ, class AF, class BF>
+DI void gemm8(f32x16 (&acc)[TM][TN], AF arow, BF brow, int K, char* smem, float& sumsq) {
+  constexpr int RA = 32 * TM * WM, RB = 32 * TN * WN;
+  constexpr int LDR = 128, STAGE = (RA + RB) * LDR;
+  static_assert(WM * WN == NWV, "waves");
+  static_assert(2 * STAGE <= SMEM_BYTES, "smem");
+  static_assert(RA <= 256 && RB <= 256 && RA % 32 == 0 && RB % 32 == 0, "shape");
   const int t = tid_(), lane = t & 63, w = t >> 6, r = lane & 31, hh = lane >> 5;
   const int wm = w % WM, wn = w / WM;
   const int row0 = t >> 3;
   const int c = (t & 7) ^ ((row0 >> 1) & 7);
-  const bf16_t* pa0 = arow(row0) + c * 8; const bf16_t* pa1 = arow(row0 + 32) + c * 8; const bf16_t* pa2 = arow(row0 + 64) + c * 8;
-  const bf16_t* pa3 = (NA > 3) ? arow(row0 + 96) + c * 8 : pa2;
-  const bf16_t* pb0 = brow(row0) + c * 8; const bf16_t* pb1 = brow(row0 + 32) + c * 8; const bf16_t* pb2 = brow(row0 + 64) + c * 8; const bf16_t* pb3 = brow(row0 + 96) + c * 8;
-  if (!pre) {
+  const bool a0v = row0 < RA, a1v = row0 + 64 < RA, a2v = row0 + 128 < RA, a3v = row0 + 192 < RA;
+  const bool b0v = row0 < RB, b1v = row0 + 64 < RB, b2v = row0 + 128 < RB, b3v = row0 + 192 < RB;
+  const bf16_t* pa0 = arow(a0v ? row0 : 0) + c * 8;
+  const bf16_t* pa1 = arow(a1v ? row0 + 64 : 0) + c * 8;
+  const bf16_t* pa2 = arow(a2v ? row0 + 128 : 0) + c * 8;
+  const bf16_t* pa3 = arow(a3v ? row0 + 192 : 0) + c * 8;
+  const bf16_t* pb0 = brow(b0v ? row0 : 0) + c * 8;
+  const bf16_t* pb1 = brow(b1v ? row0 + 64 : 0) + c * 8;
+  const bf16_t* pb2 = brow(b2v ? row0 + 128 : 0) + c * 8;
+  const bf16_t* pb3 = brow(b3v ? row0 + 192 : 0) + c * 8;
+  {
     char* l_ = smem + t * 16; char* m_ = l_ + RA * LDR;
-    GLDS(pa0, l_); GLDS(pa1, l_ + 4096); GLDS(pa2, l_ + 8192); if (NA > 3) GLDS(pa3, l_ + 12288);
-    GLDS(pb0, m_); GLDS(pb1, m_ + 4096); GLDS(pb2, m_ + 8192); GLDS(pb3, m_ + 12288);
+    if (a0v) GLDS(pa0, l_); if (a1v) GLDS(pa1, l_ + 8192); if (a2v) GLDS(pa2, l_ + 16384); if (a3v) GLDS(pa3, l_ + 24576);
+    if (b0v) GLDS(pb0, m_); if (b1v) GLDS(pb1, m_ + 8192); if (b2v) GLDS(pb2, m_ + 16384); if (b3v) GLDS(pb3, m_ + 24576);
   }
   wait_vm0(); bar_();
   const int nk = K >> 6;
   const int sw = (r >> 1) & 7;
   const int aoff = (wm * TM * 32 + r) * LDR, boff = RA * LDR + (wn * TN * 32 + r) * LDR;
-  auto compute = [&](const char* cur, char* nxt, bool issue, const bf16_t* q0, const bf16_t* q1, const bf16_t* q2, const bf16_t* q3,
-                     const bf16_t* s0, const bf16_t* s1, const bf16_t* s2, const bf16_t* s3) {
+  auto compute = [&](const char* cur, char* nxt, int ko, bool issue) {
     const char* As = cur + aoff;
     const char* Bs = cur + boff;
     char* l_ = nxt + t * 16; char* m_ = l_ + RA * LDR;
@@ -106,60 +110,47 @@
     LOADF(a0, b0, 0);
     LOADF(a1, b1, 1);
     SB_;
-    if (issue) { GLDS(q0, l_); GLDS(q1, l_ + 4096); }
+    if (issue) { if (a0v) GLDS(pa0 + ko, l_); if (a1v) GLDS(pa1 + ko, l_ + 8192); }
     SB_;
     __builtin_amdgcn_s_setprio(1);
     MMF(a0, b0);
     LOADF(a0, b0, 2);
     SB_;
-    if (issue) { GLDS(q2, l_ + 8192); if (NA > 3) GLDS(q3, l_ + 12288); }
+    if (issue) { if (a2v) GLDS(pa2 + ko, l_ + 16384); if (a3v) GLDS(pa3 + ko, l_ + 24576); }
     SB_;
     MMF(a1, b1);
     LOADF(a1, b1, 3);
     SB_;
-    if (issue) { GLDS(s0, m_); GLDS(s1, m_ + 4096); }
+    if (issue) { if (b0v) GLDS(pb0 + ko, m_); if (b1v) GLDS(pb1 + ko, m_ + 8192); }
     SB_;
     MMF(a0, b0);
     SB_;
-    if (issue) { GLDS(s2, m_ + 8192); GLDS(s3, m_ + 12288); }
+    if (issue) { if (b2v) GLDS(pb2 + ko, m_ + 16384); if (b3v) GLDS(pb3 + ko, m_ + 24576); }
     SB_;
     MMF(a1, b1);
     __builtin_amdgcn_s_setprio(0);
   };
   for (int kt = 0; kt < nk - 1; ++kt) {
-    const int ko = (kt + 1) * 64;
-    SB_;
-    compute(smem + (kt & 1) * STAGE, smem + ((kt + 1) & 1) * STAGE, true, pa0 + ko, pa1 + ko, pa2 + ko, pa3 + ko, pb0 + ko, pb1 + ko, pb2 + ko, pb3 + ko);
+    SB_;
+    compute(smem + (kt & 1) * STAGE, smem + ((kt + 1) & 1) * STAGE, (kt + 1) * 64, true);
     SB_;
     wait_vm0(); bar_();
   }
-  {
-    const bf16_t *q0 = pa0, *q1 = pa0, *q2 = pa0, *q3 = pa0, *s0 = pa0, *s1 = pa0, *s2 = pa0, *s3 = pa0;
-    if (hasNext) {
-      q0 = arowN(row0) + c * 8; q1 = arowN(row0 + 32) + c * 8; q2 = arowN(row0 + 64) + c * 8; q3 = (NA > 3) ? arowN(row0 + 96) + c * 8 : q2;
-      s0 = browN(row0) + c * 8; s1 = browN(row0 + 32) + c * 8; s2 = browN(row0 + 64) + c * 8; s3 = browN(row0 + 96) + c * 8;
-    }
-    SB_;
-    compute(smem + ((nk - 1) & 1) * STAGE, smem, hasNext, q0, q1, q2, q3, s0, s1, s2, s3);
-    SB_;
-    lds_sync();
-  }
-}
-template <int TM, int TN, int WM, int WN, bool SUMSQ, class AF, class BF>
-DI void gemm_core(f32x16 (&acc)[TM][TN], AF arow, BF brow, int K, char* smem, float& sumsq) {
-  gemm_core2<TM, TN, WM, WN, SUMSQ>(acc, arow, brow, K, smem, sumsq, false, false, arow, brow);
-}
-
-constexpr int LDT = 272;
-template <class F>
-DI void stage_tile(const f32x16 (&acc)[2][2], char* tile, F f) {
+  SB_;
+  compute(smem + ((nk - 1) & 1) * STAGE, smem, 0, false);
+  SB_;
+  lds_sync();
+}
+
+template <int TM, int TN, int WM, int WN, class F>
+DI void stage_tile(const f32x16 (&acc)[TM][TN], char* tile, int pitch, F f) {
   const int t = tid_(), lane = t & 63, w = t >> 6, r = lane & 31, hh = lane >> 5;
-  const int wm = w & 1, wn = w >> 1;
-#pragma unroll
-  for (int tm = 0; tm < 2; ++tm)
-#pragma unroll
-    for (int tn = 0; tn < 2; ++tn) {
-      char* d = tile + (wn * 64 + tn * 32 + r) * LDT + (wm * 64 + tm * 32 + 4 * hh) * 2;
+  const int wm = w % WM, wn = w / WM;
+#pragma unroll
+  for (int tm = 0; tm < TM; ++tm)
+#pragma unroll
+    for (int tn = 0; tn < TN; ++tn) {
+      char* d = tile + (wn * TN * 32 + tn * 32 + r) * pitch + (wm * TM * 32 + tm * 32 + 4 * hh) * 2;
 #pragma unroll
       for (int q = 0; q < 4; ++q) {
         uint2 o; o.x = pk_bf16(f(acc[tm][tn][4 * q]), f(acc[tm][tn][4 * q + 1])); o.y = pk_bf16(f(acc[tm][tn][4 * q + 2]), f(acc[tm][tn][4 * q + 3]));
@@ -168,15 +159,12 @@
     }
 }
 template <class RF>
-DI void copy_tile(const char* tile, RF dst, int nch) {
-  const int t = tid_(), ch = t & 15, r0 = t >> 4;
-  if (ch < nch) {
-#pragma unroll
-    for (int i = 0; i < 8; ++i) {
-      const int row = r0 + 16 * i;
-      const uint4 v = *(const uint4*)(tile + row * LDT + ch * 16);
-      *(uint4*)(dst(row) + ch * 8) = v;
-    }
+DI void copy_tile(const char* tile, int pitch, int rows, int lch, RF dst, int ch0, int ch1) {
+  const int t = tid_();
+  const int total = rows << lch;
+  for (int id = t; id < total; id += NTH) {
+    const int row = id >> lch, ch = id & ((1 << lch) - 1);
+    if (ch >= ch0 && ch < ch1) *(uint4*)(dst(row) + ch * 8) = *(const uint4*)(tile + row * pitch + ch * 16);
   }
 }
 
@@ -193,8 +181,8 @@
   const bool nvalid = (n0 + nn) < j.n_cnt;
   __syncthreads();
 #pragma unroll 4
-  for (int i = 0; i < 16; ++i) {
-    const int kk = kq + 4 * i;
+  for (int i = 0; i < 8; ++i) {
+    const int kk = kq + 8 * i;
     float v = 0.f;
     if (nvalid) {
       v = src[(size_t)(k0 + kk) * j.ldS + j.n_off + n0 + nn];
@@ -203,18 +191,15 @@
     T[nn * 66 + kk] = f2bf(v);
   }
   __syncthreads();
-  const int n = t >> 2, part = t & 3;
+  const int n = t >> 3, part = t & 7;
   if (n0 + n < j.n_cnt) {
-    const unsigned* tp = (const unsigned*)(T + n * 66 + part * 16);
-    uint4 o0, o1;
-    o0.x = tp[0]; o0.y = tp[1]; o0.z = tp[2]; o0.w = tp[3];
-    o1.x = tp[4]; o1.y = tp[5]; o1.z = tp[6]; o1.w = tp[7];
+    const unsigned* tp = (const unsigned*)(T + n * 66 + part * 8);
+    uint4 o0; o0.x = tp[0]; o0.y = tp[1]; o0.z = tp[2]; o0.w = tp[3];
     const int f = n0 + n;
     int drow;
     if (j.mode == 0) drow = j.dst_row0 + f;
-    else drow = (f >> 6) * 128 + ((f & 63) >> 5) * 64 + (j.mode == 2 ? 32 : 0) + (f & 31);
-    uint4* dp = (uint4*)(dst + (size_t)drow * j.K + k0 + part * 16);
-    dp[0] = o0; dp[1] = o1;
+    else drow = (f >> 7) * 256 + ((f >> 6) & 1) * 128 + (((f >> 5) & 1) * 2 + (j.mode == 2 ? 1 : 0)) * 32 + (f & 31);
+    *(uint4*)(dst + (size_t)drow * j.K + k0 + part * 8) = o0;
   }
 }
 
@@ -229,35 +214,32 @@
 #pragma unroll 1
   for (int kc = 0; kc < 8; ++kc) {
     __syncthreads();
-    for (int idx = t; idx < 33 * 128; idx += 256) {
+    for (int idx = t; idx < 33 * 128; idx += NTH) {
       const int r = idx >> 7, kk = idx & 127;
       float v = (r < 32) ? p.c[r * DM + kc * 128 + kk] : p.c_ctx[kc * 128 + kk];
       Ssm[idx] = v * sigmoidf_(v);
     }
     __syncthreads();
-#pragma unroll 1
-    for (int kk = 0; kk < 8; kk += 4) {
-      const int k = kc * 128 + kg * 8 + kk;
-      const float w0 = p.w_mod[(size_t)(k + 0) * 6144 + j0 + cgi];
-      const float w1 = p.w_mod[(size_t)(k + 1) * 6144 + j0 + cgi];
-      const float w2 = p.w_mod[(size_t)(k + 2) * 6144 + j0 + cgi];
-      const float w3 = p.w_mod[(size_t)(k + 3) * 6144 + j0 + cgi];
-#pragma unroll
-      for (int r = 0; r < 33; ++r) {
-        const float4 s = *(const float4*)(Ssm + r * 128 + kg * 8 + kk);
-        acc[r] += s.x * w0 + s.y * w1 + s.z * w2 + s.w * w3;
-      }
+    const int k = kc * 128 + kg * 4;
+    const float w0 = p.w_mod[(size_t)(k + 0) * 6144 + j0 + cgi];
+    const float w1 = p.w_mod[(size_t)(k + 1) * 6144 + j0 + cgi];
+    const float w2 = p.w_mod[(size_t)(k + 2) * 6144 + j0 + cgi];
+    const float w3 = p.w_mod[(size_t)(k + 3) * 6144 + j0 + cgi];
+#pragma unroll
+    for (int r = 0; r < 33; ++r) {
+      const float4 s = *(const float4*)(Ssm + r * 128 + kg * 4);
+      acc[r] += s.x * w0 + s.y * w1 + s.z * w2 + s.w * w3;
     }
   }
   __syncthreads();
 #pragma unroll
   for (int r = 0; r < 33; ++r) red[(kg * 33 + r) * 16 + cgi] = acc[r];
   __syncthreads();
-  for (int idx = t; idx < 33 * 16; idx += 256) {
+  for (int idx = t; idx < 33 * 16; idx += NTH) {
     const int r = idx >> 4, cc = idx & 15;
     float s = 0.f;
 #pragma unroll
-    for (int g = 0; g < 16; ++g) s += red[(g * 33 + r) * 16 + cc];
+    for (int g = 0; g < 32; ++g) s += red[(g * 33 + r) * 16 + cc];
     p.mod[r * 6144 + j0 + cc] = s + p.b_mod[j0 + cc];
   }
 }
@@ -269,8 +251,8 @@
   const int nMisc = 3;
   const int nT = p.n_ttiles;
   const int total = nMod + nT + nPos + nMisc;
-  float* ctab = (float*)(smem + 65536 - 8192 - 1024);
-  for (int j = t; j < 2048; j += 256) ctab[j] = cospif((float)j * (1.f / 1024.f));
+  float* ctab = (float*)(smem + 98304);
+  for (int j = t; j < 2048; j += NTH) ctab[j] = cospif((float)j * (1.f / 1024.f));
   __syncthreads();
   for (int it = blockIdx.x; it < total; it += gridDim.x) {
     if (it < nMod) { mod_item(p, it, smem); continue; }
@@ -284,7 +266,7 @@
     }
     u -= nT;
     if (u < nPos) {
-      for (int e = t; e < 8 * 256; e += 256) {
+      for (int e = t; e < 8 * 256; e += NTH) {
         const int R = u * 8 + (e >> 8), c8 = (e & 255) * 8;
         const int part = R >= 1152 ? 1 : 0, k = R - part * 1152;
         float v[8];
@@ -300,13 +282,13 @@
     }
     u -= nPos;
     if (u == 0) {
-      for (int e = t; e < 256 * 128; e += 256) {
+      for (int e = t; e < 256 * 128; e += NTH) {
         const int m2 = e >> 7, cc = e & 127, mm = m2 & 127;
         float v = (m2 < 128) ? ctab[(mm * cc * 16) & 2047] : ctab[(mm * cc * 16 - 512) & 2047];
         p.chanT[e] = f2bf(v);
       }
     } else if (u == 1) {
-      for (int e = t; e < 64 * 8; e += 256) {
+      for (int e = t; e < 64 * 8; e += NTH) {
         const int pos = e >> 3, jf = e & 7;
         const float inv = 1.0f / powf(10000.0f, (float)jf / 8.0f);
         const float ang = (float)pos * inv;
@@ -315,15 +297,15 @@
       }
     } else {
       uint4 z; z.x = z.y = z.z = z.w = 0u;
-      uint4* dp = (uint4*)(p.WinT + (size_t)N_IN * DM);
-      for (int e = t; e < (NINP - N_IN) * DM / 8; e += 256) dp[e] = z;
+      uint4* dp = (uint4*)(p.WinT + (size_t)672 * DM);
+      for (int e = t; e < 96 * DM / 8; e += NTH) dp[e] = z;
     }
   }
 }
 
 DI void phase1(const Params& p) {
   const int t_ = tid_(); const int lane = t_ & 63, w = t_ >> 6;
-  const int gw = blockIdx.x * 4 + w, nw = gridDim.x * 4;
+  const int gw = blockIdx.x * NWV + w, nw = gridDim.x * NWV;
   for (int R0 = gw; R0 < NT + NC; R0 += 2 * nw) {
     const int R1 = R0 + nw; const bool has1 = R1 < NT + NC;
     const float* src0 = (R0 < NT) ? p.x + (size_t)R0 * DM : p.ctx + (size_t)(R0 - NT) * DM;
@@ -359,49 +341,33 @@
 
 DI void phase2(const Params& p, char* smem) {
   const int xcd = blockIdx.x & 7, jl = blockIdx.x >> 3, nl = gridDim.x >> 3;
-  auto decode = [&](int L, int& tokTile, int& ft) {
-    if (L < 1664) { const int tg = L / 208, rem = L % 208; ft = rem >> 3; tokTile = xcd * 64 + tg * 8 + (rem & 7); }
-    else { const int u = L - 1664; tokTile = 512 + xcd * 8 + u / 3; const int q = u % 3; ft = (q == 2) ? 25 : 3 + q; }
-  };
-  bool pre = false;
-  for (int L = jl; L < 1664 + 24; L += nl) {
-    int tokTile, ft, tokTileN = 0, ftN = 0;
-    decode(L, tokTile, ft);
-    const bool lat = L < 1664;
-    const int Ln = L + nl; const bool hasNext = Ln < 1664 + 24;
-    if (hasNext) decode(Ln, tokTileN, ftN);
-    f32x16 acc[2][2];
-#pragma unroll
-    for (int a = 0; a < 2; ++a)
+  for (int L = jl; L < 416 + 8; L += nl) {
+    int tokTile, ft; const bool lat = L < 416;
+    if (lat) { const int tg = L / 104, rem = L % 104; ft = rem >> 3; tokTile = xcd * 32 + tg * 8 + (rem & 7); }
+    else { const int u = L - 416; tokTile = 256 + xcd * 4 + (u >> 1); ft = 1 + (u & 1); }
+    f32x16 acc[4][2];
+#pragma unroll
+    for (int a = 0; a < 4; ++a)
 #pragma unroll
       for (int b = 0; b < 2; ++b) acc[a][b] = zero16();
-    const bf16_t* Ab = p.WinT + (size_t)ft * 128 * DM;
-    const bf16_t* Bb = p.h + (size_t)tokTile * 128 * DM;
-    const bf16_t* AbN = p.WinT + (size_t)ftN * 128 * DM;
-    const bf16_t* BbN = p.h + (size_t)tokTileN * 128 * DM;
+    const bf16_t* Ab = p.WinT + (size_t)ft * 256 * DM;
+    const bf16_t* Bb = p.h + (size_t)tokTile * 256 * DM;
     float dummy = 0.f;
-    gemm_core2<2, 2, 2, 2, false>(acc, [&](int row) { return Ab + (size_t)row * DM; }, [&](int row) { return Bb + (size_t)row * DM; }, DM, smem, dummy,
-                                  pre, hasNext, [&](int row) { return AbN + (size_t)row * DM; }, [&](int row) { return BbN + (size_t)row * DM; });
-    pre = hasNext;
-    {
-      bf16_t* base; int ld, nch = 16; bool sg = false;
-      const int tok0 = tokTile * 128;
-      if (lat) {
-        if (ft < 5) { base = p.pqkv + (size_t)tok0 * LDQKV + ft * 128; ld = LDQKV; }
-        else if (ft < 9) { base = p.pf + (size_t)tok0 * 512 + (ft - 5) * 128; ld = 512; }
-        else if (ft < 25) { base = p.pg + (size_t)tok0 * 2048 + (ft - 9) * 128; ld = 2048; sg = true; }
-        else { base = p.pqkv + (size_t)tok0 * LDQKV + 640; ld = LDQKV; nch = 4; }
-      } else {
-        const int ct0 = tok0 - NT;
-        if (ft < 5) { base = p.pckv + (size_t)ct0 * LDCKV + (ft - 3) * 128; ld = LDCKV; }
-        else { base = p.pckv + (size_t)ct0 * LDCKV + 256; ld = LDCKV; nch = 4; }
-      }
-      char* tile = smem + EPI_OFF;
-      if (sg) stage_tile(acc, tile, [](float v) { return sigmoidf_(v); });
-      else stage_tile(acc, tile, [](float v) { return v; });
-      lds_sync();
-      copy_tile(tile, [&](int row) { return base + (size_t)row * ld; }, nch);
-    }
+    gemm8<4, 2, 2, 4, false>(acc, [&](int row) { return Ab + (size_t)row * DM; }, [&](int row) { return Bb + (size_t)row * DM; }, DM, smem, dummy);
+    if (ft >= 5) stage_tile<4, 2, 2, 4>(acc, smem, 528, [](float v) { return sigmoidf_(v); });
+    else stage_tile<4, 2, 2, 4>(acc, smem, 528, [](float v) { return v; });
+    lds_sync();
+    if (lat) {
+      const size_t tok0 = (size_t)tokTile * 256;
+      if (ft < 3) { bf16_t* base = p.pqkv + tok0 * LDQKV + ft * 256; copy_tile(smem, 528, 256, 5, [&](int row) { return base + (size_t)row * LDQKV; }, 0, ft == 2 ? 20 : 32); }
+      else if (ft < 5) { bf16_t* base = p.pf + tok0 * 512 + (ft - 3) * 256; copy_tile(smem, 528, 256, 5, [&](int row) { return base + (size_t)row * 512; }, 0, 32); }
+      else { bf16_t* base = p.pg + tok0 * 2048 + (ft - 5) * 256; copy_tile(smem, 528, 256, 5, [&](int row) { return base + (size_t)row * 2048; }, 0, 32); }
+    } else {
+      const size_t ct0 = (size_t)(tokTile - 256) * 256;
+      bf16_t* base = p.pckv + ct0 * LDCKV + ft * 256 - 384;
+      copy_tile(smem, 528, 256, 5, [&](int row) { return base + (size_t)row * LDCKV; }, ft == 1 ? 16 : 0, ft == 1 ? 32 : 20);
+    }
+    lds_sync();
   }
 }
 
@@ -409,23 +375,22 @@
 
 DI void phase3(const Params& p, char* smem) {
   const int t = tid_(), lane = t & 63, w = t >> 6, r = lane & 31, hh = lane >> 5;
-  const int nKV = 576, nQ = 512, nCh = 512;
+  const int nKV = 288, nQ = 256, nCh = 128;
   const int xcd = blockIdx.x & 7, jl = blockIdx.x >> 3, nl = gridDim.x >> 3;
   for (int it = jl; it < nKV + nQ + nCh; it += nl) {
     if (it < nKV) {
       const int tl_ = it >> 3, hd = it & 7;
-      const bool lat = tl_ < 64;
-      const int tokTile = lat ? xcd * 64 + tl_ : 512 + xcd * 8 + (tl_ - 64);
+      const bool lat = tl_ < 32;
       const bf16_t* Bb; int ldb; const bf16_t* kpeb;
       int b, key0;
-      if (lat) { Bb = p.pqkv + (size_t)tokTile * 128 * LDQKV + QL; ldb = LDQKV; kpeb = p.pqkv + (size_t)tokTile * 128 * LDQKV + 640; b = tokTile >> 4; key0 = (tokTile & 15) * 128; }
-      else { const int ct = tokTile - 512; Bb = p.pckv + (size_t)ct * 128 * LDCKV; ldb = LDCKV; kpeb = Bb + 256; b = ct >> 1; key0 = SEQ + (ct & 1) * 128; }
+      if (lat) { const int tokTile = xcd * 32 + tl_; Bb = p.pqkv + (size_t)tokTile * 256 * LDQKV + QL; ldb = LDQKV; kpeb = p.pqkv + (size_t)tokTile * 256 * LDQKV + 640; b = tokTile >> 3; key0 = (tokTile & 7) * 256; }
+      else { const int ct = xcd * 4 + (tl_ - 32); Bb = p.pckv + (size_t)ct * 256 * LDCKV; ldb = LDCKV; kpeb = Bb + 256; b = ct; key0 = SEQ; }
       const bf16_t* Ab = p.WkvT + (size_t)hd * 128 * KVL;
       f32x16 acc[4][1];
 #pragma unroll
       for (int a = 0; a < 4; ++a) acc[a][0] = zero16();
       float sumsq = 0.f;
-      gemm_core<4, 1, 1, 4, true>(acc, [&](int row) { return Ab + (size_t)row * KVL; }, [&](int row) { return Bb + (size_t)row * ldb; }, KVL, smem, sumsq);
+      gemm8<4, 1, 1, 8, true>(acc, [&](int row) { return Ab + (size_t)row * KVL; }, [&](int row) { return Bb + (size_t)row * ldb; }, KVL, smem, sumsq);
       sumsq += __shfl_xor(sumsq, 32);
       const float ra = rsqrtf(sumsq * (1.f / KVL) + EPS);
       const int tl = w * 32 + r;
@@ -455,7 +420,7 @@
         for (int i = 0; i < 4; ++i) { rope_pair(kp[i], kp[i + 4], tr + 2 * i); rope_pair(kp[8 + i], kp[12 + i], tc + 2 * i); }
       }
       {
-        char* kt_ = smem; char* vt_ = smem + 128 * 208;
+        char* kt_ = smem; char* vt_ = smem + 256 * 208;
         char* kd = kt_ + tl * 208;
 #pragma unroll
         for (int tm = 0; tm < 2; ++tm)
@@ -474,36 +439,37 @@
 #pragma unroll
         for (int tm = 2; tm < 4; ++tm)
 #pragma unroll
-          for (int i = 0; i < 16; ++i) *(bf16_t*)(vt_ + ((tm - 2) * 32 + crow(i, hh)) * 272 + tl * 2) = f2bf(acc[tm][0][i]);
-        __syncthreads();
+          for (int i = 0; i < 16; ++i) *(bf16_t*)(vt_ + ((tm - 2) * 32 + crow(i, hh)) * 528 + tl * 2) = f2bf(acc[tm][0][i]);
+        lds_sync();
+        const int tc_ = tid_();
         bf16_t* Kg = p.K + ((size_t)(b * NH + hd) * NKEY + key0) * QKD;
 #pragma unroll
         for (int i = 0; i < 6; ++i) {
-          const int id = t + 256 * i, row = id / 12, ch = id % 12;
+          const int id = tc_ + NTH * i, row = id / 12, ch = id % 12;
           *(uint4*)(Kg + row * QKD + ch * 8) = *(const uint4*)(kt_ + row * 208 + ch * 16);
         }
         bf16_t* Vg = p.Vt + (size_t)(b * NH + hd) * VD * NKEY + key0;
 #pragma unroll
         for (int i = 0; i < 4; ++i) {
-          const int row = (t >> 4) + 16 * i, ch = t & 15;
-          *(uint4*)(Vg + (size_t)row * NKEY + ch * 8) = *(const uint4*)(vt_ + row * 272 + ch * 16);
+          const int row = (tc_ >> 5) + 16 * i, ch = tc_ & 31;
+          *(uint4*)(Vg + (size_t)row * NKEY + ch * 8) = *(const uint4*)(vt_ + row * 528 + ch * 16);
         }
-        __syncthreads();
+        lds_sync();
       }
     } else if (it < nKV + nQ) {
       const int u = it - nKV;
-      const int tokTile = xcd * 64 + (u >> 3), hd = u & 7;
-      const bf16_t* Bb = p.pqkv + (size_t)tokTile * 128 * LDQKV;
+      const int tokTile = xcd * 32 + (u >> 3), hd = u & 7;
+      const bf16_t* Bb = p.pqkv + (size_t)tokTile * 256 * LDQKV;
       const bf16_t* Ab = p.WqT + (size_t)hd * QKD * QL;
       f32x16 acc[3][1];
 #pragma unroll
       for (int a = 0; a < 3; ++a) acc[a][0] = zero16();
       float sumsq = 0.f;
-      gemm_core<3, 1, 1, 4, true>(acc, [&](int row) { return Ab + (size_t)row * QL; }, [&](int row) { return Bb + (size_t)row * LDQKV; }, QL, smem, sumsq);
+      gemm8<3, 1, 1, 8, true>(acc, [&](int row) { return Ab + (size_t)row * QL; }, [&](int row) { return Bb + (size_t)row * LDQKV; }, QL, smem, sumsq);
       sumsq += __shfl_xor(sumsq, 32);
       const float ra = rsqrtf(sumsq * (1.f / QL) + EPS);
       const int tl = w * 32 + r;
-      const int b = tokTile >> 4, pos = (tokTile & 15) * 128 + tl;
+      const int b = tokTile >> 3, pos = (tokTile & 7) * 256 + tl;
       float ss = 0.f;
 #pragma unroll
       for (int tm = 0; tm < 3; ++tm)
@@ -538,64 +504,63 @@
             uint2 o; o.x = pk_bf16(acc[tm][0][4 * q] * qs, acc[tm][0][4 * q + 1] * qs); o.y = pk_bf16(acc[tm][0][4 * q + 2] * qs, acc[tm][0][4 * q + 3] * qs);
             *(uint2*)(qd + (tm * 32 + 8 * q + 4 * hh) * 2) = o;
           }
-        __syncthreads();
-        bf16_t* Qg = p.Q + ((size_t)(b * NH + hd) * SEQ + (tokTile & 15) * 128) * QKD;
+        lds_sync();
+        const int tc_ = tid_();
+        bf16_t* Qg = p.Q + ((size_t)(b * NH + hd) * SEQ + (tokTile & 7) * 256) * QKD;
 #pragma unroll
         for (int i = 0; i < 6; ++i) {
-          const int id = t + 256 * i, row = id / 12, ch = id % 12;
+          const int id = tc_ + NTH * i, row = id / 12, ch = id % 12;
           *(uint4*)(Qg + row * QKD + ch * 8) = *(const uint4*)(smem + row * 208 + ch * 16);
         }
-        __syncthreads();
+        lds_sync();
       }
     } else {
       const int u = it - nKV - nQ;
-      const int ft = u & 1, tt = (u >> 1) & 15, g = (u >> 5) & 3, b = xcd * 4 + (u >> 7);
-      const int wm = w & 1, wn = w >> 1;
-      const bf16_t* Ab = p.chanT + (size_t)ft * 128 * 128;
-      const bf16_t* Bb = p.pf + (size_t)(b * SEQ + tt * 128) * 512 + g * 128;
-      f32x16 acc[2][2];
-#pragma unroll
-      for (int a = 0; a < 2; ++a)
+      const int tt = u & 7, g = (u >> 3) & 3, b = xcd * 4 + (u >> 5);
+      const bf16_t* Tb = p.chanT;
+      const bf16_t* Fb = p.pf + (size_t)(b * SEQ + tt * 256) * 512 + g * 128;
+      f32x16 acc[4][2];
+#pragma unroll
+      for (int a = 0; a < 4; ++a)
 #pragma unroll
         for (int c = 0; c < 2; ++c) acc[a][c] = zero16();
       float dummy = 0.f;
-      gemm_core<2, 2, 2, 2, false>(acc, [&](int row) { return Bb + (size_t)row * 512; }, [&](int row) { return Ab + (size_t)row * 128; }, 128, smem, dummy);
-      stage_tile(acc, smem, [](float v) { return v; });
-      __syncthreads();
-      bf16_t* dst0 = p.ABt + ((size_t)(b * 512 + g * 128)) * 4096 + ft * 2048 + tt * 128;
-      copy_tile(smem, [&](int row) { return dst0 + (size_t)row * 4096; }, 16);
-      __syncthreads();
+      gemm8<4, 2, 2, 4, false>(acc, [&](int row) { return Fb + (size_t)row * 512; }, [&](int row) { return Tb + (size_t)row * 128; }, 128, smem, dummy);
+      stage_tile<4, 2, 2, 4>(acc, smem, 528, [](float v) { return v; });
+      lds_sync();
+      bf16_t* dst0 = p.ABt + ((size_t)(b * 512 + g * 128)) * 4096 + tt * 256;
+      copy_tile(smem, 528, 256, 5, [&](int row) { return dst0 + (size_t)(row & 127) * 4096 + (row >> 7) * 2048; }, 0, 32);
+      lds_sync();
     }
   }
 }
 
 DI void attn_item(const Params& p, int it, char* smem) {
   const int t = tid_(), lane = t & 63, w = t >> 6, r = lane & 31, hh = lane >> 5;
-  const int qt = it & 15, bh = it >> 4;
+  const int qt = it & 7, bh = it >> 3;
   constexpr int KROW = 208, VROW = 136, KBYTES = 64 * KROW, STAGE = KBYTES + 64 * VROW;
   const bf16_t* Kb = p.K + (size_t)bh * NKEY * QKD;
   const bf16_t* Vb = p.Vt + (size_t)bh * VD * NKEY;
-  const int qpos = qt * 128 + w * 32 + r;
+  const int qpos = qt * 256 + w * 32 + r;
   const bf16_t* Qp = p.Q + ((size_t)bh * SEQ + qpos) * QKD + hh * 8;
   bf16x8 qf[6];
 #pragma unroll
   for (int c = 0; c < 6; ++c) qf[c] = *(const bf16x8*)(Qp + c * 16);
   f32x16 o[2]; o[0] = zero16(); o[1] = zero16();
   float mrun = -INFINITY, lrun = 0.f;
-  const int kid0 = t, kid1 = t + 256, kid2 = t + 512;
-  const int kgo0 = (kid0 / 12) * QKD + (kid0 % 12) * 8, kgo1 = (kid1 / 12) * QKD + (kid1 % 12) * 8, kgo2 = (kid2 / 12) * QKD + (kid2 % 12) * 8;
-  const int klo0 = (kid0 / 12) * KROW + (kid0 % 12) * 16, klo1 = (kid1 / 12) * KROW + (kid1 % 12) * 16, klo2 = (kid2 / 12) * KROW + (kid2 % 12) * 16;
-  const int vid0 = t, vid1 = t + 256;
-  const int vgo0 = (vid0 >> 3) * NKEY + (vid0 & 7) * 8, vgo1 = (vid1 >> 3) * NKEY + (vid1 & 7) * 8;
-  const int vlo0 = KBYTES + (vid0 >> 3) * VROW + (vid0 & 7) * 16, vlo1 = KBYTES + (vid1 >> 3) * VROW + (vid1 & 7) * 16;
-  uint4 rk0, rk1, rk2, rv0, rv1;
-  rk0 = *(const uint4*)(Kb + kgo0); rk1 = *(const uint4*)(Kb + kgo1); rk2 = *(const uint4*)(Kb + kgo2);
-  rv0 = *(const uint4*)(Vb + vgo0); rv1 = *(const uint4*)(Vb + vgo1);
-  __builtin_amdgcn_sched_barrier(0);
+  const int kid0 = t, kid1 = (t & 255) + 512;
+  const bool k1v = t < 256;
+  const int kgo0 = (kid0 / 12) * QKD + (kid0 % 12) * 8, kgo1 = (kid1 / 12) * QKD + (kid1 % 12) * 8;
+  const int klo0 = (kid0 / 12) * KROW + (kid0 % 12) * 16, klo1 = (kid1 / 12) * KROW + (kid1 % 12) * 16;
+  const int vgo0 = (t >> 3) * NKEY + (t & 7) * 8;
+  const int vlo0 = KBYTES + (t >> 3) * VROW + (t & 7) * 16;
+  uint4 rk0, rk1, rv0;
+  rk0 = *(const uint4*)(Kb + kgo0); rk1 = *(const uint4*)(Kb + kgo1);
+  rv0 = *(const uint4*)(Vb + vgo0);
+  SB_;
 #define ATT_STORE(base) do { \
-    *(uint4*)((base) + klo0) = rk0; *(uint4*)((base) + klo1) = rk1; *(uint4*)((base) + klo2) = rk2; \
-    { uint2* d = (uint2*)((base) + vlo0); d[0] = make_uint2(rv0.x, rv0.y); d[1] = make_uint2(rv0.z, rv0.w); } \
-    { uint2* d = (uint2*)((base) + vlo1); d[0] = make_uint2(rv1.x, rv1.y); d[1] = make_uint2(rv1.z, rv1.w); } } while (0)
+    *(uint4*)((base) + klo0) = rk0; if (k1v) *(uint4*)((base) + klo1) = rk1; \
+    { uint2* d = (uint2*)((base) + vlo0); d[0] = make_uint2(rv0.x, rv0.y); d[1] = make_uint2(rv0.z, rv0.w); } } while (0)
   ATT_STORE(smem);
   __syncthreads();
   constexpr int NKT = NKEY / 64;
@@ -604,10 +569,10 @@
     const bool more = kt + 1 < NKT;
     if (more) {
       const bf16_t* kn = Kb + (size_t)(kt + 1) * 64 * QKD; const bf16_t* vn = Vb + (kt + 1) * 64;
-      rk0 = *(const uint4*)(kn + kgo0); rk1 = *(const uint4*)(kn + kgo1); rk2 = *(const uint4*)(kn + kgo2);
-      rv0 = *(const uint4*)(vn + vgo0); rv1 = *(const uint4*)(vn + vgo1);
-    }
-    __builtin_amdgcn_sched_barrier(0);
+      rk0 = *(const uint4*)(kn + kgo0); rk1 = *(const uint4*)(kn + kgo1);
+      rv0 = *(const uint4*)(vn + vgo0);
+    }
+    SB_;
     f32x16 s[2];
 #pragma unroll
     for (int t2 = 0; t2 < 2; ++t2) {
@@ -616,7 +581,7 @@
 #pragma unroll
       for (int c = 0; c < 6; ++c) { const bf16x8 kf = *(const bf16x8*)(kp + c * 32); s[t2] = MFMA(kf, qf[c], s[t2]); }
     }
-    __builtin_amdgcn_sched_barrier(0);
+    SB_;
     float mx = s[0][0];
 #pragma unroll
     for (int i = 0; i < 16; ++i) { mx = fmaxf(mx, s[0][i]); mx = fmaxf(mx, s[1][i]); }
@@ -632,7 +597,7 @@
     lrun = lrun * alpha + ls;
 #pragma unroll
     for (int i = 0; i < 16; ++i) { o[0][i] *= alpha; o[1][i] *= alpha; }
-    __builtin_amdgcn_sched_barrier(0);
+    SB_;
 #pragma unroll
     for (int t2 = 0; t2 < 2; ++t2)
 #pragma unroll
@@ -649,7 +614,7 @@
           o[vt] = MFMA(__builtin_bit_cast(bf16x8, vu), pb, o[vt]);
         }
       }
-    __builtin_amdgcn_sched_barrier(0);
+    SB_;
     if (more) { char* nxt = smem + ((kt + 1) & 1) * STAGE; ATT_STORE(nxt); }
     __syncthreads();
   }
@@ -668,14 +633,13 @@
 
 DI void phase4(const Params& p, char* smem) {
   const int t = tid_(), lane = t & 63, w = t >> 6, r = lane & 31, hh = lane >> 5;
-  const int nDft = 144, nAtt = 512;
+  const int nDft = 72, nAtt = 256;
   const int xcd = blockIdx.x & 7, jl = blockIdx.x >> 3, nl = gridDim.x >> 3;
-  bool dftPre = false;
   for (int it = jl; it < nDft + nAtt; it += nl) {
     if (it < nDft) {
-      const int bl = it / 36, rem = it % 36, ct = rem / 9, kt = rem % 9, b = xcd * 4 + bl;
-      const int wm = w & 1, wn = w >> 1;
-      const bf16_t* Ab = p.ABt + (size_t)(b * 512 + ct * 128) * 4096;
+      const int bl = it / 18, rem = it % 18, ct = rem / 9, kt = rem % 9, b = xcd * 4 + bl;
+      const int wm = w & 3, wn = w >> 2;
+      const bf16_t* Ab = p.ABt + (size_t)(b * 512 + ct * 256) * 4096;
       const bf16_t* Cb = p.posM + (size_t)kt * 128 * 2048;
       const bf16_t* Sb = p.posM + (size_t)(1152 + kt * 128) * 2048;
       f32x16 acc1[2][2], acc2[2][2];
@@ -684,22 +648,15 @@
 #pragma unroll
         for (int c = 0; c < 2; ++c) { acc1[a][c] = zero16(); acc2[a][c] = zero16(); }
       float dummy = 0.f;
-      const int itn = it + nl; const bool hasNext = itn < nDft;
-      const int remn = itn % 36, ctn = remn / 9, ktn = remn % 9, bn = xcd * 4 + itn / 36;
-      const bf16_t* AbN = p.ABt + (size_t)(bn * 512 + ctn * 128) * 4096;
-      const bf16_t* CbN = p.posM + (size_t)ktn * 128 * 2048;
-      gemm_core2<2, 2, 2, 2, false>(acc1, [&](int row) { return Ab + (size_t)row * 4096; }, [&](int row) { return Cb + (size_t)row * 2048; }, 2048, smem, dummy,
-                                    dftPre, true, [&](int row) { return Ab + (size_t)row * 4096 + 2048; }, [&](int row) { return Sb + (size_t)row * 2048; });
-      gemm_core2<2, 2, 2, 2, false>(acc2, [&](int row) { return Ab + (size_t)row * 4096 + 2048; }, [&](int row) { return Sb + (size_t)row * 2048; }, 2048, smem, dummy,
-                                    true, hasNext, [&](int row) { return AbN + (size_t)row * 4096; }, [&](int row) { return CbN + (size_t)row * 2048; });
-      dftPre = hasNext;
+      gemm8<2, 2, 4, 2, false>(acc1, [&](int row) { return Ab + (size_t)row * 4096; }, [&](int row) { return Cb + (size_t)row * 2048; }, 2048, smem, dummy);
+      gemm8<2, 2, 4, 2, false>(acc2, [&](int row) { return Ab + (size_t)row * 4096 + 2048; }, [&](int row) { return Sb + (size_t)row * 2048; }, 2048, smem, dummy);
       const float sc = 1.f / 512.f;
 #pragma unroll
       for (int tm = 0; tm < 2; ++tm)
 #pragma unroll
         for (int tn = 0; tn < 2; ++tn) {
           const int kpos = kt * 128 + wn * 64 + tn * 32 + r;
-          const int moff = ct * 128 + wm * 64 + tm * 32 + 4 * hh;
+          const int moff = ct * 256 + wm * 64 + tm * 32 + 4 * hh;
           if (kpos <= 1024) {
             bf16_t* d = p.four_o + (size_t)(b * SEQ + kpos) * 512 + moff;
 #pragma unroll
@@ -720,17 +677,16 @@
           }
         }
     } else {
-      attn_item(p, xcd * 512 + (it - nDft), smem);
+      attn_item(p, xcd * 256 + (it - nDft), smem);
     }
   }
 }
 
 DI void phase5(const Params& p, char* smem) {
-  const int t = tid_(), lane = t & 63, w = t >> 6, r = lane & 31, hh = lane >> 5;
-  const int wm = w & 1, wn = w >> 1;
+  const int t = tid_();
   const int xcd = blockIdx.x & 7, jl = blockIdx.x >> 3, nl = gridDim.x >> 3;
-  for (int L = jl; L < 512; L += nl) {
-    const int tokTile = xcd * 64 + (L >> 6) * 8 + (L & 7), nt = (L >> 3) & 7;
+  for (int L = jl; L < 256; L += nl) {
+    const int tokTile = xcd * 64 + (L >> 5) * 8 + (L & 7), nt = (L >> 3) & 3;
     f32x16 acc1[2][2], acc2[2][2];
 #pragma unroll
     for (int a = 0; a < 2; ++a)
@@ -738,33 +694,33 @@
       for (int c = 0; c < 2; ++c) { acc1[a][c] = zero16(); acc2[a][c] = zero16(); }
     float dummy = 0.f;
     {
-      const bf16_t* Ab = p.WoT + (size_t)nt * 128 * 512; const bf16_t* Bb = p.attn_o + (size_t)tokTile * 128 * 512;
-      gemm_core<2, 2, 2, 2, false>(acc1, [&](int row) { return Ab + (size_t)row * 512; }, [&](int row) { return Bb + (size_t)row * 512; }, 512, smem, dummy);
+      const bf16_t* Ab = p.WoT + (size_t)nt * 256 * 512; const bf16_t* Bb = p.attn_o + (size_t)tokTile * 128 * 512;
+      gemm8<2, 2, 4, 2, false>(acc1, [&](int row) { return Ab + (size_t)row * 512; }, [&](int row) { return Bb + (size_t)row * 512; }, 512, smem, dummy);
     }
     {
-      const bf16_t* Ab = p.WfT + (size_t)nt * 128 * 512; const bf16_t* Bb = p.four_o + (size_t)tokTile * 128 * 512;
-      gemm_core<2, 2, 2, 2, false>(acc2, [&](int row) { return Ab + (size_t)row * 512; }, [&](int row) { return Bb + (size_t)row * 512; }, 512, smem, dummy);
+      const bf16_t* Ab = p.WfT + (size_t)nt * 256 * 512; const bf16_t* Bb = p.four_o + (size_t)tokTile * 128 * 512;
+      gemm8<2, 2, 4, 2, false>(acc2, [&](int row) { return Ab + (size_t)row * 512; }, [&](int row) { return Bb + (size_t)row * 512; }, 512, smem, dummy);
     }
     {
-      char* t1 = smem; char* t2 = smem + 128 * LDT;
-      stage_tile(acc1, t1, [](float v) { return v; });
-      stage_tile(acc2, t2, [](float v) { return v; });
-      __syncthreads();
-      const int ch = t & 15, r0 = t >> 4;
+      char* t1 = smem; char* t2 = smem + 128 * 528;
+      stage_tile<2, 2, 4, 2>(acc1, t1, 528, [](float v) { return v; });
+      stage_tile<2, 2, 4, 2>(acc2, t2, 528, [](float v) { return v; });
+      lds_sync();
+      const int ch = t & 31, r0 = t >> 5;
 #pragma unroll
       for (int i = 0; i < 8; ++i) {
         const int row = r0 + 16 * i;
         const size_t tok = (size_t)tokTile * 128 + row;
-        const uint4 u1 = *(const uint4*)(t1 + row * LDT + ch * 16), u2 = *(const uint4*)(t2 + row * LDT + ch * 16);
-        const uint4 ga = *(const uint4*)(p.pg + tok * 2048 + nt * 128 + ch * 8), gb = *(const uint4*)(p.pg + tok * 2048 + 1024 + nt * 128 + ch * 8);
+        const uint4 u1 = *(const uint4*)(t1 + row * 528 + ch * 16), u2 = *(const uint4*)(t2 + row * 528 + ch * 16);
+        const uint4 ga = *(const uint4*)(p.pg + tok * 2048 + nt * 256 + ch * 8), gb = *(const uint4*)(p.pg + tok * 2048 + 1024 + nt * 256 + ch * 8);
         uint4 o;
         o.x = pk_bf16(bf_lo(ga.x) * bf_lo(u1.x) + bf_lo(gb.x) * bf_lo(u2.x), bf_hi(ga.x) * bf_hi(u1.x) + bf_hi(gb.x) * bf_hi(u2.x));
         o.y = pk_bf16(bf_lo(ga.y) * bf_lo(u1.y) + bf_lo(gb.y) * bf_lo(u2.y), bf_hi(ga.y) * bf_hi(u1.y) + bf_hi(gb.y) * bf_hi(u2.y));
         o.z = pk_bf16(bf_lo(ga.z) * bf_lo(u1.z) + bf_lo(gb.z) * bf_lo(u2.z), bf_hi(ga.z) * bf_hi(u1.z) + bf_hi(gb.z) * bf_hi(u2.z));
         o.w = pk_bf16(bf_lo(ga.w) * bf_lo(u1.w) + bf_lo(gb.w) * bf_lo(u2.w), bf_hi(ga.w) * bf_hi(u1.w) + bf_hi(gb.w) * bf_hi(u2.w));
-        *(uint4*)(p.m + tok * DM + nt * 128 + ch * 8) = o;
-      }
-      __syncthreads();
+        *(uint4*)(p.m + tok * DM + nt * 256 + ch * 8) = o;
+      }
+      lds_sync();
     }
   }
 }
@@ -773,47 +729,46 @@
   const int t = tid_(), lane = t & 63, w = t >> 6, r = lane & 31, hh = lane >> 5;
   const int wm = w & 1, wn = w >> 1;
   const int xcd = blockIdx.x & 7, jl = blockIdx.x >> 3, nl = gridDim.x >> 3;
-  for (int L = jl; L < 512; L += nl) {
-    const int tokTile = xcd * 64 + (L >> 6) * 8 + (L & 7), nt = (L >> 3) & 7;
-    f32x16 acc[2][2];
-#pragma unroll
-    for (int a = 0; a < 2; ++a)
+  for (int L = jl; L < 128; L += nl) {
+    const int tokTile = xcd * 32 + (L >> 5) * 8 + (L & 7), nt = (L >> 3) & 3;
+    f32x16 acc[4][2];
+#pragma unroll
+    for (int a = 0; a < 4; ++a)
 #pragma unroll
       for (int c = 0; c < 2; ++c) acc[a][c] = zero16();
     float dummy = 0.f;
-    const bf16_t* Wb = p.WoutT + (size_t)nt * 128 * DM; const bf16_t* Mb = p.m + (size_t)tokTile * 128 * DM;
-    gemm_core<2, 2, 2, 2, false>(acc, [&](int row) { return Wb + (size_t)row * DM; }, [&](int row) { return Mb + (size_t)row * DM; }, DM, smem, dummy);
-#pragma unroll
-    for (int tm = 0; tm < 2; ++tm)
-#pragma unroll
-      for (int tn = 0; tn < 2; ++tn) {
-        char* d = smem + (wn * 64 + tn * 32 + r) * 528 + (wm * 64 + tm * 32 + 4 * hh) * 4;
+    const bf16_t* Wb = p.WoutT + (size_t)nt * 256 * DM; const bf16_t* Mb = p.m + (size_t)tokTile * 256 * DM;
+    gemm8<4, 2, 2, 4, false>(acc, [&](int row) { return Wb + (size_t)row * DM; }, [&](int row) { return Mb + (size_t)row * DM; }, DM, smem, dummy);
+    const int ch = t & 63, r0 = t >> 6;
+    const float4 g = *(const float4*)(p.mod + (tokTile >> 3) * 6144 + 2048 + nt * 256 + ch * 4);
+#pragma unroll
+    for (int tn = 0; tn < 2; ++tn) {
+#pragma unroll
+      for (int tm = 0; tm < 4; ++tm) {
+        char* d = smem + (wn * 32 + r) * 1040 + (wm * 128 + tm * 32 + 4 * hh) * 4;
 #pragma unroll
         for (int q = 0; q < 4; ++q) *(float4*)(d + 32 * q) = make_float4(acc[tm][tn][4 * q], acc[tm][tn][4 * q + 1], acc[tm][tn][4 * q + 2], acc[tm][tn][4 * q + 3]);
       }
-    __syncthreads();
-    {
-      const int ch = t & 31, r0 = t >> 5;
-      const float4 g = *(const float4*)(p.mod + (tokTile >> 4) * 6144 + 2048 + nt * 128 + ch * 4);
+      lds_sync();
 #pragma unroll 4
       for (int i = 0; i < 16; ++i) {
         const int row = r0 + 8 * i;
-        const float4 a = *(const float4*)(smem + row * 528 + ch * 16);
-        const size_t o = ((size_t)tokTile * 128 + row) * DM + nt * 128 + ch * 4;
+        const float4 a = *(const float4*)(smem + row * 1040 + ch * 16);
+        const size_t o = ((size_t)tokTile * 256 + (row >> 5) * 64 + tn * 32 + (row & 31)) * DM + nt * 256 + ch * 4;
         const float4 xv = *(const float4*)(p.x + o);
         *(float4*)(p.out + o) = make_float4(xv.x + g.x * a.x, xv.y + g.y * a.y, xv.z + g.z * a.z, xv.w + g.w * a.w);
       }
-    }
-    __syncthreads();
+      lds_sync();
+    }
   }
 }
 
 DI void phase7(const Params& p, char* smem) {
   const int t = tid_(), lane = t & 63, w = t >> 6;
   float* wr = (float*)smem;
-  for (int idx = t; idx < DM * NE; idx += 256) { const int d = idx >> 4, e = idx & 15; wr[e * DM + d] = p.w_router[idx]; }
+  for (int idx = t; idx < DM * NE; idx += NTH) { const int d = idx >> 4, e = idx & 15; wr[e * DM + d] = p.w_router[idx]; }
   __syncthreads();
-  const int gw = blockIdx.x * 4 + w, nw = gridDim.x * 4;
+  const int gw = blockIdx.x * NWV + w, nw = gridDim.x * NWV;
   for (int R = gw; R < NT; R += nw) {
     asm volatile("" ::: "memory");
     const float* src = p.out + (size_t)R * DM;
@@ -884,7 +839,7 @@
 
 DI void phase8(const Params& p) {
   const int t_ = tid_(); const int lane = t_ & 63, w = t_ >> 6;
-  const int gw = blockIdx.x * 4 + w, nw = gridDim.x * 4;
+  const int gw = blockIdx.x * NWV + w, nw = gridDim.x * NWV;
   for (int pr = gw; pr < NB * NE; pr += nw) {
     const float* a = p.aff + (size_t)pr * SEQ;
     unsigned u[32];
@@ -922,72 +877,65 @@
   const int t = tid_(), lane = t & 63, w = t >> 6, r = lane & 31, hh = lane >> 5;
   const int wm = w & 1, wn = w >> 1;
   const int xcd = blockIdx.x & 7, jl = blockIdx.x >> 3, nl = gridDim.x >> 3;
-  for (int L = jl; L < 1024; L += nl) {
-    const int e = xcd * 2 + (L >> 9), rem = L & 511, ft = (rem >> 3) & 7, st = rem & 1, b = (rem >> 6) * 4 + ((rem & 7) >> 1);
+  for (int L = jl; L < 256; L += nl) {
+    const int e = xcd * 2 + (L >> 7), rem = L & 127, ft = (rem >> 3) & 3, b = (rem >> 5) * 8 + (rem & 7);
     const int be = b * NE + e;
-    const bf16_t* Ab = p.WguT + ((size_t)e * 1024 + ft * 128) * DM;
-    const int* ib = p.idx + be * CAP + st * 128;
+    const bf16_t* Ab = p.WguT + ((size_t)e * 1024 + ft * 256) * DM;
+    const int* ib = p.idx + be * CAP;
     const bf16_t* hb = p.h2 + (size_t)b * SEQ * DM;
-    f32x16 acc[2][2];
-#pragma unroll
-    for (int a = 0; a < 2; ++a)
+    f32x16 acc[4][2];
+#pragma unroll
+    for (int a = 0; a < 4; ++a)
 #pragma unroll
       for (int c = 0; c < 2; ++c) acc[a][c] = zero16();
     float dummy = 0.f;
-    gemm_core<2, 2, 2, 2, false>(acc, [&](int row) { return Ab + (size_t)row * DM; }, [&](int row) { return hb + (size_t)ib[row] * DM; }, DM, smem, dummy);
-    {
-#pragma unroll
-      for (int tn = 0; tn < 2; ++tn) {
-        char* d = smem + (wn * 64 + tn * 32 + r) * 144 + (wm * 32 + 4 * hh) * 2;
+    gemm8<4, 2, 2, 4, false>(acc, [&](int row) { return Ab + (size_t)row * DM; }, [&](int row) { return hb + (size_t)ib[row] * DM; }, DM, smem, dummy);
+#pragma unroll
+    for (int tn = 0; tn < 2; ++tn)
+#pragma unroll
+      for (int pr = 0; pr < 2; ++pr) {
+        char* d = smem + (wn * 64 + tn * 32 + r) * 272 + (wm * 64 + pr * 32 + 4 * hh) * 2;
 #pragma unroll
         for (int q = 0; q < 4; ++q) {
           float v[4];
 #pragma unroll
-          for (int j = 0; j < 4; ++j) { const float g = acc[0][tn][4 * q + j], uu = acc[1][tn][4 * q + j]; v[j] = g * sigmoidf_(g) * uu; }
+          for (int j = 0; j < 4; ++j) { const float g = acc[2 * pr][tn][4 * q + j], uu = acc[2 * pr + 1][tn][4 * q + j]; v[j] = g * sigmoidf_(g) * uu; }
           uint2 ou; ou.x = pk_bf16(v[0], v[1]); ou.y = pk_bf16(v[2], v[3]);
           *(uint2*)(d + 16 * q) = ou;
         }
       }
-      __syncthreads();
-      const int ch = t & 7, r0 = t >> 3;
-#pragma unroll
-      for (int i = 0; i < 4; ++i) {
-        const int row = r0 + 32 * i;
-        const uint4 v = *(const uint4*)(smem + row * 144 + ch * 16);
-        *(uint4*)(p.hmid + ((size_t)be * CAP + st * 128 + row) * DE + ft * 64 + ch * 8) = v;
-      }
-      __syncthreads();
-    }
+    lds_sync();
+    bf16_t* hd_ = p.hmid + (size_t)be * CAP * DE + ft * 128;
+    copy_tile(smem, 272, 256, 4, [&](int row) { return hd_ + (size_t)row * DE; }, 0, 16);
+    lds_sync();
   }
 }
 
 DI void phase10(const Params& p, char* smem) {
-  const int t = tid_(), lane = t & 63, w = t >> 6, r = lane & 31, hh = lane >> 5;
-  const int wm = w & 1, wn = w >> 1;
   const int xcd = blockIdx.x & 7, jl = blockIdx.x >> 3, nl = gridDim.x >> 3;
-  for (int L = jl; L < 1024; L += nl) {
-    const int e = xcd * 2 + (L >> 9), rem = L & 511, nt = (rem >> 3) & 7, st = rem & 1, b = (rem >> 6) * 4 + ((rem & 7) >> 1);
+  for (int L = jl; L < 256; L += nl) {
+    const int e = xcd * 2 + (L >> 7), rem = L & 127, nt = (rem >> 3) & 3, b = (rem >> 5) * 8 + (rem & 7);
     const int be = b * NE + e;
-    const bf16_t* Hb = p.hmid + ((size_t)be * CAP + st * 128) * DE;
-    const bf16_t* Wb = p.WdT + ((size_t)e * DM + nt * 128) * DE;
-    f32x16 acc[2][2];
-#pragma unroll
-    for (int a = 0; a < 2; ++a)
+    const bf16_t* Hb = p.hmid + (size_t)be * CAP * DE;
+    const bf16_t* Wb = p.WdT + ((size_t)e * DM + nt * 256) * DE;
+    f32x16 acc[4][2];
+#pragma unroll
+    for (int a = 0; a < 4; ++a)
 #pragma unroll
       for (int c = 0; c < 2; ++c) acc[a][c] = zero16();
     float dummy = 0.f;
-    gemm_core<2, 2, 2, 2, false>(acc, [&](int row) { return Wb + (size_t)row * DE; }, [&](int row) { return Hb + (size_t)row * DE; }, DE, smem, dummy);
-    stage_tile(acc, smem, [](float v) { return v; });
-    __syncthreads();
-    bf16_t* yb = p.Y + ((size_t)be * CAP + st * 128) * DM + nt * 128;
-    copy_tile(smem, [&](int row) { return yb + (size_t)row * DM; }, 16);
-    __syncthreads();
+    gemm8<4, 2, 2, 4, false>(acc, [&](int row) { return Wb + (size_t)row * DE; }, [&](int row) { return Hb + (size_t)row * DE; }, DE, smem, dummy);
+    stage_tile<4, 2, 2, 4>(acc, smem, 528, [](float v) { return v; });
+    lds_sync();
+    bf16_t* yb = p.Y + (size_t)be * CAP * DM + nt * 256;
+    copy_tile(smem, 528, 256, 5, [&](int row) { return yb + (size_t)row * DM; }, 0, 32);
+    lds_sync();
   }
 }
 
 DI void phase11(const Params& p) {
   const int t_ = tid_(); const int lane = t_ & 63, w = t_ >> 6;
-  const int gw = blockIdx.x * 4 + w, nw = gridDim.x * 4;
+  const int gw = blockIdx.x * NWV + w, nw = gridDim.x * NWV;
   for (int R = gw; R < NT; R += nw) {
     const int b = R >> 11, tq = R & 2047;
     const int myslot = (lane < NE) ? p.inv[((size_t)(b * NE + lane)) * SEQ + tq] : -1;
@@ -1020,25 +968,20 @@
   }
 }
 
-__global__ void __launch_bounds__(256, 2) mega_kernel(Params p) {
+__global__ void __launch_bounds__(NTH, 2) mega_kernel(Params p) {
   cg::grid_group grid = cg::this_grid();
   __shared__ __attribute__((aligned(16))) char smem[SMEM_BYTES];
-#ifndef REPMASK
-#define REPMASK 0
-#endif
-#define RUNPH(k, call) for (int rep_ = 0; rep_ < (((REPMASK) >> (k)) & 1) + 1; ++rep_) { call; grid.sync(); }
-  RUNPH(0, phase0(p, smem))
-  RUNPH(1, phase1(p))
-  RUNPH(2, phase2(p, smem))
-  RUNPH(3, phase3(p, smem))
-  RUNPH(4, phase4(p, smem))
-  RUNPH(5, phase5(p, smem))
-  RUNPH(6, phase6(p, smem))
-  RUNPH(7, phase7(p, smem))
-  RUNPH(8, phase8(p))
-  RUNPH(9, phase9(p, smem))
-  phase10(p, smem);
-  grid.sync();
+  phase0(p, smem);  grid.sync();
+  phase1(p);        grid.sync();
+  phase2(p, smem);  grid.sync();
+  phase3(p, smem);  grid.sync();
+  phase4(p, smem);  grid.sync();
+  phase5(p, smem);  grid.sync();
+  phase6(p, smem);  grid.sync();
+  phase7(p, smem);  grid.sync();
+  phase8(p);        grid.sync();
+  phase9(p, smem);  grid.sync();
+  phase10(p, smem); grid.sync();
   phase11(p);
 }
 
@@ -1052,16 +995,15 @@
     int dev = 0, cus = 0, per_cu = 0;
     (void)hipGetDevice(&dev);
     (void)hipDeviceGetAttribute(&cus, hipDeviceAttributeMultiprocessorCount, dev);
-    (void)hipOccupancyMaxActiveBlocksPerMultiprocessor(&per_cu, mega_kernel, 256, 0);
-    if (per_cu > 2) per_cu = 2;
+    (void)hipOccupancyMaxActiveBlocksPerMultiprocessor(&per_cu, mega_kernel, NTH, 0);
+    if (per_cu > 1) per_cu = 1;
     if (per_cu < 1) per_cu = 1;
     grid_blocks = (cus * per_cu) & ~7;
     if (grid_blocks < 8) grid_blocks = 8;
   }
   Params p;
   memset(&p, 0, sizeof(p));
-  const float* x = (const float*)d_in[0];
-  p.x = x; p.c = (const float*)d_in[1]; p.ctx = (const float*)d_in[2]; p.c_ctx = (const float*)d_in[3];
+  p.x = (const float*)d_in[0]; p.c = (const float*)d_in[1]; p.ctx = (const float*)d_in[2]; p.c_ctx = (const float*)d_in[3];
   p.w_mod = (const float*)d_in[4]; p.b_mod = (const float*)d_in[5]; p.norm1_g = (const float*)d_in[6];
   const float* w_in = (const float*)d_in[7];
   const float* q_a_g = (const float*)d_in[8];
@@ -1096,7 +1038,7 @@
   p.gate = (float*)alloc((size_t)NB * NE * CAP * 4);
   p.idx = (int*)alloc((size_t)NB * NE * CAP * 4);
   p.inv = (int*)alloc((size_t)NB * NE * SEQ * 4);
-  p.pckv = (bf16_t*)alloc((size_t)NC * LDCKV * 2);
+  p.pckv = (bf16_t*)alloc((size_t)NC * LDCKV * 2 + 4096);
   char* regA = alloc((size_t)(NT + NC) * DM * 2);
   p.h = (bf16_t*)regA; p.ABt = (bf16_t*)regA; p.h2 = (bf16_t*)regA;
   char* regB1 = alloc((size_t)NT * LDQKV * 2);
@@ -1121,17 +1063,16 @@
   job(0, w_e_gate, p.WguT, nullptr, DM, DE, 0, DE, 0, 1, NE, (long)DM * DE, (long)1024 * DM);
   job(1, w_e_up, p.WguT, nullptr, DM, DE, 0, DE, 0, 2, NE, (long)DM * DE, (long)1024 * DM);
   job(2, w_e_down, p.WdT, nullptr, DE, DM, 0, DM, 0, 0, NE, (long)DE * DM, (long)DM * DE);
-  job(3, w_in, p.WinT, nullptr, DM, N_IN, 0, 640, 0, 0, 1, 0, 0);
-  job(4, w_in, p.WinT, nullptr, DM, N_IN, 672, 2560, 640, 0, 1, 0, 0);
-  job(5, w_in, p.WinT, nullptr, DM, N_IN, 640, 32, 3200, 0, 1, 0, 0);
-  job(6, w_q_up, p.WqT, q_a_g, QL, 768, 0, 768, 0, 0, 1, 0, 0);
-  job(7, w_kv_up, p.WkvT, kv_a_g, KVL, 1024, 0, 1024, 0, 0, 1, 0, 0);
-  job(8, w_o_attn, p.WoT, nullptr, 512, DM, 0, DM, 0, 0, 1, 0, 0);
-  job(9, w_fourier, p.WfT, nullptr, 512, DM, 0, DM, 0, 0, 1, 0, 0);
-  job(10, w_out, p.WoutT, nullptr, DM, DM, 0, DM, 0, 0, 1, 0, 0);
+  job(3, w_in, p.WinT, nullptr, DM, N_IN, 0, 672, 0, 0, 1, 0, 0);
+  job(4, w_in, p.WinT, nullptr, DM, N_IN, 672, 2560, 768, 0, 1, 0, 0);
+  job(5, w_q_up, p.WqT, q_a_g, QL, 768, 0, 768, 0, 0, 1, 0, 0);
+  job(6, w_kv_up, p.WkvT, kv_a_g, KVL, 1024, 0, 1024, 0, 0, 1, 0, 0);
+  job(7, w_o_attn, p.WoT, nullptr, 512, DM, 0, DM, 0, 0, 1, 0, 0);
+  job(8, w_fourier, p.WfT, nullptr, 512, DM, 0, DM, 0, 0, 1, 0, 0);
+  job(9, w_out, p.WoutT, nullptr, DM, DM, 0, DM, 0, 0, 1, 0, 0);
   p.n_ttiles = ts;
 
   void* args[] = {&p};
-  hipError_t e = hipLaunchCooperativeKernel((void*)mega_kernel, dim3(grid_blocks), dim3(256), args, 0, stream);
+  hipError_t e = hipLaunchCooperativeKernel((void*)mega_kernel, dim3(grid_blocks), dim3(NTH), args, 0, stream);
   if (e != hipSuccess) fprintf(stderr, "cooperative launch failed: %s (grid %d)\n", hipGetErrorString(e), grid_blocks);
 }
```

After: 3.681 ms. -4.6%, faster.
